# Kernel optimization log

Measured on AMD Instinct MI355X. Metric: run time of the kernel, lower is better.

The kernel has to match this reference:

```python
"""One layer of a hybrid decoder trunk: parallel DSA-style sparse attention and RWKV-7 time-mixing branches with a Griffin-style gated merge, then a SwiGLU FFN, a Gemma-3n-style per-layer embedding, and a final RMSNorm.

Inputs:
  x         (BATCH, SEQ, D_MODEL) float32  residual stream
  p         (DEPTH, BATCH, SEQ, D_PLE) float32  per-layer input embeddings
  positions (BATCH, SEQ) int32  rotary positions
  plus all learned parameters, each stacked with a leading DEPTH axis.
Output: (BATCH, SEQ, D_MODEL).
"""
import jax, jax.numpy as jnp
from jax import lax

D_MODEL = 4096
BATCH = 2
SEQ = 8192
DEPTH = 1

N_HEADS_A = 16
HEAD_DIM_A = 128
N_KV_A = 4
D_A = N_HEADS_A * HEAD_DIM_A
KV_DIM = N_KV_A * HEAD_DIM_A
N_HEADS_IDX = 16
HEAD_DIM_IDX = 128
D_IDX_Q = N_HEADS_IDX * HEAD_DIM_IDX
TOPK_MAX = 256
Q_BLOCK = 128
ROPE_THETA = 10000.0
HEAD_DIM_B = 64
D_B = 2048
N_HEADS_B = D_B // HEAD_DIM_B
LORA_DECAY = 96
LORA_A = 96
LORA_GATE = 256
GN_EPS = 64e-5
IN_SIZES = (D_A, KV_DIM, KV_DIM, D_IDX_Q, HEAD_DIM_IDX, N_HEADS_IDX, D_B, D_B, D_B)
D_IN = D_A + 2 * KV_DIM + D_IDX_Q + HEAD_DIM_IDX + N_HEADS_IDX + 3 * D_B
D_FF = ((8 * D_MODEL // 3 + 255) // 256) * 256
D_PLE = 256
RMS_EPS = 1e-6


def _rms(x):
    x32 = x.astype(jnp.float32)
    return (x32 * lax.rsqrt(jnp.mean(x32 * x32, axis=-1, keepdims=True) + RMS_EPS)).astype(x.dtype)


def rmsnorm(x, g):
    return _rms(x) * g


def rope(t, positions):
    d = t.shape[-1]
    inv_freq = ROPE_THETA ** (-jnp.arange(0, d, 2, dtype=jnp.float32) / d)
    ang = positions.astype(jnp.float32)[..., None] * inv_freq
    cos = jnp.cos(ang)[:, :, None, :].astype(t.dtype)
    sin = jnp.sin(ang)[:, :, None, :].astype(t.dtype)
    t1, t2 = t[..., : d // 2], t[..., d // 2:]
    return jnp.concatenate([t1 * cos - t2 * sin, t1 * sin + t2 * cos], axis=-1)


def token_shift(t):
    return jnp.pad(t, ((0, 0), (1, 0), (0, 0)))[:, :-1]


def split_in(proj):
    outs, start = [], 0
    for size in IN_SIZES:
        outs.append(proj[..., start:start + size])
        start += size
    return outs


def dsa_attention(q, k, v, q_idx, k_idx, w_idx):
    """q: (B,S,H,hd); k,v: (B,S,G,hd); q_idx: (B,S,HI,dI); k_idx: (B,S,dI); w_idx: (B,S,HI).
    Indexer I[t,s] = sum_h w[t,h] relu(q_idx[t,h].k_idx[s]); each query keeps top-k causal keys,
    gathers them and runs softmax attention over the gathered set only. Returns (B,S,D_A)."""
    B, S = q.shape[0], q.shape[1]
    topk = min(TOPK_MAX, S // 4)
    nb = S // Q_BLOCK
    key_pos = jnp.arange(S)

    def to_blocks(t):
        return jnp.moveaxis(t.reshape((B, nb, Q_BLOCK) + t.shape[2:]), 1, 0)

    def one_block(args):
        blk, q_blk, qi_blk, wi_blk = args
        q_pos = blk * Q_BLOCK + jnp.arange(Q_BLOCK)
        causal = key_pos[None, :] <= q_pos[:, None]
        logits = jnp.einsum('bqhd,bsd->bqhs', qi_blk, k_idx) * (HEAD_DIM_IDX ** -0.5)
        score = jnp.einsum('bqh,bqhs->bqs', wi_blk, jax.nn.relu(logits)).astype(jnp.float32)
        score = jnp.where(causal[None], score, -jnp.inf)
        _, idx = lax.top_k(score, topk)
        k_sel = jax.vmap(lambda kk, ii: kk[ii])(k, idx)
        v_sel = jax.vmap(lambda vv, ii: vv[ii])(v, idx)
        qg = q_blk.reshape(B, Q_BLOCK, N_KV_A, N_HEADS_A // N_KV_A, HEAD_DIM_A)
        s = jnp.einsum('bqgnd,bqkgd->bqgnk', qg, k_sel).astype(jnp.float32) * (HEAD_DIM_A ** -0.5)
        valid = idx <= q_pos[None, :, None]
        s = jnp.where(valid[:, :, None, None, :], s, -jnp.inf)
        prob = jax.nn.softmax(s, axis=-1).astype(v.dtype)
        o = jnp.einsum('bqgnk,bqkgd->bqgnd', prob, v_sel)
        return o.reshape(B, Q_BLOCK, D_A)

    out = lax.map(one_block, (jnp.arange(nb), to_blocks(q), to_blocks(q_idx), to_blocks(w_idx)))
    return jnp.moveaxis(out, 0, 1).reshape(B, S, D_A)


def rwkv7_time_mix(xn, r, k, v, mu_rkv, mu_wag, w0, w1, w2, a0, a1, a2, g1, g2,
                   k_k, k_a, r_k, ln_w, ln_b):
    """RWKV-7 time mixing. xn: (B,S,D); r,k,v: (B,S,D_B) from the combined projection. Returns (B,S,D_B)."""
    B, S, _ = xn.shape
    dt = xn.dtype
    r = r + (token_shift(r) - r) * mu_rkv[0]
    k = k + (token_shift(k) - k) * mu_rkv[1]
    v = v + (token_shift(v) - v) * mu_rkv[2]
    xx = token_shift(xn) - xn
    xw = xn + xx * mu_wag[0]
    xa = xn + xx * mu_wag[1]
    xg = xn + xx * mu_wag[2]
    w = -jax.nn.softplus(-(w0 + jnp.tanh(xw @ w1) @ w2)) - 0.5
    decay = jnp.exp(-jnp.exp(w.astype(jnp.float32)))
    a = jax.nn.sigmoid(a0 + (xa @ a1) @ a2)
    g = jax.nn.sigmoid(xg @ g1) @ g2
    kk = (k * k_k).astype(jnp.float32).reshape(B, S, N_HEADS_B, HEAD_DIM_B)
    kk = kk / jnp.maximum(jnp.linalg.norm(kk, axis=-1, keepdims=True), 1e-12)
    k = k * (1.0 + (a - 1.0) * k_a)

    def heads(t):
        return jnp.moveaxis(t.astype(jnp.float32).reshape(B, S, N_HEADS_B, HEAD_DIM_B), 1, 0)

    a_h = a.astype(jnp.float32).reshape(B, S, N_HEADS_B, HEAD_DIM_B)
    xs = (heads(r), heads(decay), heads(k), heads(v),
          jnp.moveaxis(-kk, 1, 0), jnp.moveaxis(kk * a_h, 1, 0))

    def step(state, inp):
        r_t, w_t, k_t, v_t, a_t, b_t = inp
        sa = jnp.einsum('bhij,bhj->bhi', state, a_t)
        state = (state * w_t[:, :, None, :] + sa[..., None] * b_t[:, :, None, :]
                 + v_t[..., None] * k_t[:, :, None, :])
        return state, jnp.einsum('bhij,bhj->bhi', state, r_t)

    state0 = jnp.zeros((B, N_HEADS_B, HEAD_DIM_B, HEAD_DIM_B), jnp.float32)
    _, y = lax.scan(step, state0, xs)
    y = jnp.moveaxis(y, 0, 1)
    mu = jnp.mean(y, axis=-1, keepdims=True)
    var = jnp.mean(jnp.square(y - mu), axis=-1, keepdims=True)
    y = ((y - mu) * lax.rsqrt(var + GN_EPS)).reshape(B, S, D_B).astype(dt) * ln_w + ln_b
    rh = r.reshape(B, S, N_HEADS_B, HEAD_DIM_B)
    kh = k.reshape(B, S, N_HEADS_B, HEAD_DIM_B)
    vh = v.reshape(B, S, N_HEADS_B, HEAD_DIM_B)
    bonus = jnp.sum(rh * kh * r_k, axis=-1, keepdims=True) * vh
    return (y + bonus.reshape(B, S, D_B)) * g


def setup_inputs(seed: int = 0) -> dict:
    key = jax.random.key(seed)
    ks = jax.random.split(key, 40)
    L, D = DEPTH, D_MODEL

    def nrm(k, shape, scale):
        return jax.random.normal(k, shape, jnp.float32) * scale

    def uni(k, shape):
        return jax.random.uniform(k, shape, jnp.float32)

    return {
        "x": nrm(ks[0], (BATCH, SEQ, D), 1.0),
        "p": nrm(ks[1], (L, BATCH, SEQ, D_PLE), 1.0),
        "positions": jnp.broadcast_to(jnp.arange(SEQ, dtype=jnp.int32), (BATCH, SEQ)),
        "norm_mix": 1.0 + nrm(ks[2], (L, D), 0.02),
        "w_in": nrm(ks[3], (L, D, D_IN), D ** -0.5),
        "mu_rkv": uni(ks[4], (L, 3, D_B)),
        "mu_wag": uni(ks[5], (L, 3, D)),
        "w0": nrm(ks[6], (L, D_B), 0.5),
        "w1": nrm(ks[7], (L, D, LORA_DECAY), D ** -0.5),
        "w2": nrm(ks[8], (L, LORA_DECAY, D_B), 0.1 * LORA_DECAY ** -0.5),
        "a0": nrm(ks[9], (L, D_B), 0.1),
        "a1": nrm(ks[10], (L, D, LORA_A), D ** -0.5),
        "a2": nrm(ks[11], (L, LORA_A, D_B), 0.1 * LORA_A ** -0.5),
        "g1": nrm(ks[12], (L, D, LORA_GATE), D ** -0.5),
        "g2": nrm(ks[13], (L, LORA_GATE, D_B), LORA_GATE ** -0.5),
        "k_k": 0.85 + nrm(ks[14], (L, D_B), 0.02),
        "k_a": 1.0 + nrm(ks[15], (L, D_B), 0.02),
        "r_k": nrm(ks[16], (L, N_HEADS_B, HEAD_DIM_B), 0.05),
        "ln_w": 1.0 + nrm(ks[17], (L, D_B), 0.02),
        "ln_b": nrm(ks[18], (L, D_B), 0.02),
        "w_pa": nrm(ks[19], (L, D_A, D), D_A ** -0.5),
        "w_pb": nrm(ks[20], (L, D_B, D), D_B ** -0.5),
        "w_gate": nrm(ks[21], (L, D, 2 * D), D ** -0.5),
        "b_gate": nrm(ks[22], (L, 2 * D), 0.02),
        "w_o": nrm(ks[23], (L, D, D), D ** -0.5),
        "norm_ffn": 1.0 + nrm(ks[24], (L, D), 0.02),
        "w_ffn1": nrm(ks[25], (L, D, D_FF), D ** -0.5),
        "w_ffn3": nrm(ks[26], (L, D, D_FF), D ** -0.5),
        "w_ffn2": nrm(ks[27], (L, D_FF, D), D_FF ** -0.5),
        "w_ple_gate": nrm(ks[28], (L, D, D), D ** -0.5),
        "w_ple": nrm(ks[29], (L, D_PLE, D), D_PLE ** -0.5),
        "norm_final": 1.0 + nrm(ks[30], (D,), 0.02),
    }


def reference(x, p, positions, norm_mix, w_in, mu_rkv, mu_wag, w0, w1, w2, a0, a1, a2,
              g1, g2, k_k, k_a, r_k, ln_w, ln_b, w_pa, w_pb, w_gate, b_gate, w_o,
              norm_ffn, w_ffn1, w_ffn3, w_ffn2, w_ple_gate, w_ple, norm_final):
    B, S, _ = x.shape
    h = x
    for i in range(DEPTH):
        xn = rmsnorm(h, norm_mix[i])
        q, k, v, qi, ki, wi, rb, kb, vb = split_in(xn @ w_in[i])
        q = rope(q.reshape(B, S, N_HEADS_A, HEAD_DIM_A), positions)
        k = rope(k.reshape(B, S, N_KV_A, HEAD_DIM_A), positions)
        v = v.reshape(B, S, N_KV_A, HEAD_DIM_A)
        qi = rope(qi.reshape(B, S, N_HEADS_IDX, HEAD_DIM_IDX), positions)
        ki = rope(ki[:, :, None, :], positions)[:, :, 0, :]
        wi = wi * (N_HEADS_IDX ** -0.5)
        y_a = dsa_attention(q, k, v, qi, ki, wi) @ w_pa[i]
        y_b = rwkv7_time_mix(xn, rb, kb, vb, mu_rkv[i], mu_wag[i], w0[i], w1[i], w2[i],
                             a0[i], a1[i], a2[i], g1[i], g2[i], k_k[i], k_a[i], r_k[i],
                             ln_w[i], ln_b[i]) @ w_pb[i]
        gates = jax.nn.sigmoid(xn @ w_gate[i] + b_gate[i])
        g_a, g_b = gates[..., :D_MODEL], gates[..., D_MODEL:]
        h = h + (g_a * y_a + g_b * y_b) @ w_o[i]
        xf = rmsnorm(h, norm_ffn[i])
        h = h + (jax.nn.silu(xf @ w_ffn1[i]) * (xf @ w_ffn3[i])) @ w_ffn2[i]
        h = h + jax.nn.sigmoid(_rms(h) @ w_ple_gate[i]) * (p[i] @ w_ple[i])
    return rmsnorm(h, norm_final)
```

## Files before the change

kernel.hip:

```cpp
#include <hip/hip_runtime.h>
#include <cstdio>
#include <cstdint>
__device__ __forceinline__ int lane_opaque() { int l; asm volatile("v_mbcnt_lo_u32_b32 %0, -1, 0\n\tv_mbcnt_hi_u32_b32 %0, -1, %0" : "=v"(l)); return l; }

namespace pg8 {
#define PG8_LAS __attribute__((address_space(3)))
typedef unsigned short bf16_t;
typedef short bf16x8 __attribute__((ext_vector_type(8)));
typedef float f32x4 __attribute__((ext_vector_type(4)));
typedef unsigned u32x4 __attribute__((ext_vector_type(4)));
constexpr int BM = 256, BK = 64, HALF = 128, HTB = HALF * BK * 2  , STAGE_BYTES = 8 * HTB, NXCD = 8, WGM = 8;

__host__ __device__ __forceinline__ int lds_byte(int r, int c) { const int st = (r >> 4) * 2 + (c >> 5), rr = r & 15, cc = c & 31, ob = rr * 64 + cc * 2; return st * 1024 + (ob ^ (((ob >> 9) & 1) << 5)); }
__host__ __device__ __forceinline__ void stage_rc(int b, int& R, int& C) { const int st = b / 1024, sb = b % 1024, swz = sb ^ (((sb >> 9) & 1) << 5); R = (st >> 1) * 16 + swz / 64; C = (st & 1) * 32 + (swz % 64) / 2; }
__host__ __device__ __forceinline__ int perm32(int rho) { const int n = rho >> 4, i = rho & 15; return 8 * (i >> 2) + 4 * n + (i & 3); }

struct Unit { int pm, pn; };
struct Gemm { const bf16_t* A; const bf16_t* Bt; int M, N, K; };

struct StaticOrder {
    int nM, nN, nwg, G, c;
    __host__ __device__ void init(int M, int N, int G_, int c_) { nM = M / BM; nN = N / BM; nwg = nM * nN; G = G_; c = c_; }
    __host__ __device__ bool next(int i, Unit& u) const {
        const long L = (long)i * G + c; if (L >= nwg) return false;
        int wgid = (int)L; { const int q = nwg / NXCD, r = nwg % NXCD, xcd = wgid % NXCD, off = wgid / NXCD; wgid = (xcd < r ? xcd * (q + 1) : r * (q + 1) + (xcd - r) * q) + off; }
        const int nig = WGM * nN, gid = wgid / nig, fm = gid * WGM, gsz = (nM - fm) < WGM ? (nM - fm) : WGM;
        u.pm = fm + ((wgid % nig) % gsz); u.pn = (wgid % nig) / gsz; return true;
    }
    __device__ __forceinline__ void a_ready(const Unit&) const {}
    __device__ __forceinline__ void done(const Unit&) const {}
};
__device__ __forceinline__ unsigned cvt_pk_bf16(float lo, float hi) { unsigned r; asm volatile("v_cvt_pk_bf16_f32 %0, %1, %2" : "=v"(r) : "v"(lo), "v"(hi)); return r; }
template <class Epi, class Sched, bool ALIGN_EPI = false, bool SP2 = false>
__device__ __forceinline__ void gemm_phase(PG8_LAS unsigned char* lds, const Gemm g, const Sched& S, const Epi& E, const int wid) {
    const int lane = lane_opaque(), tid = wid * 64 + lane, wr = wid >> 2, wc = wid & 3, fr = lane & 15, fq = lane >> 4;
    const int K = g.K, nt = K / BK;
    unsigned voffA[2], voffB[2];
#pragma unroll
    for (int i = 0; i < 2; ++i) { int R, C; stage_rc(tid * 16 + i * 8192, R, C); const int Rb = Epi::PERM ? ((R & ~31) + perm32(R & 31)) : R;
        voffA[i] = (unsigned)(R * K + C) * 2u; voffB[i] = (unsigned)(Rb * K + C) * 2u; }
    const size_t kstep = (size_t)(BK * 2);
    const size_t hstep = (size_t)HALF * K * 2;
    const size_t tstep = 2 * hstep;
    const unsigned ldsw = (unsigned)wid * 1024u;
    const int aoff = lds_byte(wr * 64 + fr, fq * 8), boff = lds_byte(wc * 32 + fr, fq * 8);
#define PG8_SA(b, h) (((b) * 2 + (h)) * HTB)
#define PG8_SB(b, h) ((4 + (b) * 2 + (h)) * HTB)
#define PG8_STAGE(bufoff, gbase, voff) do { _Pragma("unroll") for (int _i = 0; _i < 2; ++_i) \
        __builtin_amdgcn_global_load_lds((const unsigned*)((const char*)(gbase) + (voff)[_i]), (PG8_LAS unsigned*)(lds + (bufoff) + ldsw + _i * 8192), 16, 0, 0); } while (0)
#define PG8_LDA(dst, b, h) do { _Pragma("unroll") for (int m = 0; m < 4; ++m) _Pragma("unroll") for (int k = 0; k < 2; ++k) dst[m][k] = *(const PG8_LAS bf16x8*)(lds + PG8_SA(b, h) + aoff + m * 2048 + k * 1024); } while (0)
#define PG8_LDB(dst, b, h) do { _Pragma("unroll") for (int n = 0; n < 2; ++n) _Pragma("unroll") for (int k = 0; k < 2; ++k) dst[n][k] = *(const PG8_LAS bf16x8*)(lds + PG8_SB(b, h) + boff + n * 2048 + k * 1024); } while (0)
#define PG8_MMA(ai, bj, At, Bt) do { __builtin_amdgcn_s_setprio(1); _Pragma("unroll") for (int m = 0; m < 4; ++m) _Pragma("unroll") for (int n = 0; n < 2; ++n) _Pragma("unroll") for (int k = 0; k < 2; ++k) \
        acc[ai][bj][m][n] = __builtin_amdgcn_mfma_f32_16x16x32_bf16(Bt[n][k], At[m][k], acc[ai][bj][m][n], 0, 0, 0); __builtin_amdgcn_s_setprio(0); } while (0)
#define PG8_WAIT_V(n) asm volatile("s_waitcnt vmcnt(" #n ")" ::: "memory")
#define PG8_WAIT_L(n) asm volatile("s_waitcnt lgkmcnt(" #n ")" ::: "memory")
#define PG8_BAR __builtin_amdgcn_s_barrier()
#define PG8_SCHED __builtin_amdgcn_sched_barrier(0)
    Unit cur, nxt; int ui = 0;
    if (!S.next(0, cur)) return;
    f32x4 acc[2][2][4][2];
#pragma unroll
    for (int a = 0; a < 2; ++a)
#pragma unroll
        for (int b = 0; b < 2; ++b)
#pragma unroll
            for (int m = 0; m < 4; ++m)
#pragma unroll
                for (int n = 0; n < 2; ++n) acc[a][b][m][n] = (f32x4){0.f, 0.f, 0.f, 0.f};
    bf16x8 At[4][2], B0[2][2], B1[2][2];
    const char* cA = (const char*)g.A + (size_t)cur.pm * tstep; const char* cB = (const char*)g.Bt + (size_t)cur.pn * tstep;
    S.a_ready(cur);
    if constexpr (SP2) {
        PG8_STAGE(PG8_SB(0, 0), cB, voffB); PG8_STAGE(PG8_SB(0, 1), cB + hstep, voffB); PG8_STAGE(PG8_SA(0, 0), cA, voffA); PG8_STAGE(PG8_SA(0, 1), cA + hstep, voffA);
        if (wr == 1) PG8_BAR;
        PG8_WAIT_V(2); PG8_BAR;
        PG8_STAGE(PG8_SB(1, 0), cB + kstep, voffB); PG8_STAGE(PG8_SA(1, 0), cA + kstep, voffA); PG8_STAGE(PG8_SB(1, 1), cB + hstep + kstep, voffB);
        PG8_WAIT_V(6); PG8_BAR;
    } else {
        PG8_STAGE(PG8_SB(0, 0), cB, voffB); PG8_STAGE(PG8_SA(0, 0), cA, voffA); PG8_STAGE(PG8_SB(0, 1), cB + hstep, voffB); PG8_STAGE(PG8_SA(0, 1), cA + hstep, voffA);
        if (wr == 1) PG8_BAR;
        PG8_WAIT_V(4); PG8_BAR;
        PG8_STAGE(PG8_SB(1, 0), cB + kstep, voffB); PG8_STAGE(PG8_SA(1, 0), cA + kstep, voffA); PG8_STAGE(PG8_SB(1, 1), cB + hstep + kstep, voffB);
        PG8_WAIT_V(6); PG8_BAR;
    }
    for (;;) {
        const bool has_next = S.next(ui + 1, nxt);
        const char* nA = has_next ? (const char*)g.A + (size_t)nxt.pm * tstep : cA; const char* nB = has_next ? (const char*)g.Bt + (size_t)nxt.pn * tstep : cB;
        for (int t = 0; t < nt; t += 2) {
            const bool last = (t == nt - 2);
            const char* a1 = cA + (size_t)(t + 1) * kstep;
            const char* a2 = last ? nA : cA + (size_t)(t + 2) * kstep; const char* b2 = last ? nB : cB + (size_t)(t + 2) * kstep;
            const char* a3 = a2 + kstep; const char* b3 = b2 + kstep;
            if (last && has_next) S.a_ready(nxt);
            if constexpr (SP2) {
            PG8_LDB(B0, 0, 0); PG8_LDB(B1, 0, 1); PG8_SCHED; PG8_LDA(At, 0, 0); PG8_STAGE(PG8_SA(1, 1), a1 + hstep, voffA);
            PG8_WAIT_V(8); PG8_WAIT_L(0); PG8_BAR; PG8_MMA(0, 0, At, B0); PG8_MMA(0, 1, At, B1); PG8_BAR; PG8_SCHED;
            PG8_LDA(At, 0, 1); PG8_STAGE(PG8_SB(0, 0), b2, voffB); PG8_STAGE(PG8_SB(0, 1), b2 + hstep, voffB); PG8_STAGE(PG8_SA(0, 0), a2, voffA);
            PG8_WAIT_V(8); PG8_WAIT_L(0); PG8_BAR; PG8_MMA(1, 0, At, B0); PG8_MMA(1, 1, At, B1); PG8_BAR; PG8_SCHED;
            PG8_LDB(B0, 1, 0); PG8_LDB(B1, 1, 1); PG8_SCHED; PG8_LDA(At, 1, 0); PG8_STAGE(PG8_SA(0, 1), a2 + hstep, voffA);
            PG8_WAIT_V(8); PG8_WAIT_L(0); PG8_BAR; PG8_MMA(0, 0, At, B0); PG8_MMA(0, 1, At, B1); PG8_BAR; PG8_SCHED;
            PG8_LDA(At, 1, 1); PG8_STAGE(PG8_SB(1, 0), b3, voffB); PG8_STAGE(PG8_SB(1, 1), b3 + hstep, voffB); PG8_STAGE(PG8_SA(1, 0), a3, voffA);
            PG8_WAIT_V(8); PG8_WAIT_L(0); PG8_BAR; PG8_MMA(1, 0, At, B0); PG8_MMA(1, 1, At, B1); PG8_BAR; PG8_SCHED;
            } else {
            PG8_LDB(B0, 0, 0); PG8_SCHED; PG8_LDA(At, 0, 0); PG8_STAGE(PG8_SA(1, 1), a1 + hstep, voffA);
            PG8_WAIT_L(8); PG8_BAR; PG8_WAIT_L(0); PG8_MMA(0, 0, At, B0); PG8_BAR; PG8_SCHED;
            PG8_LDB(B1, 0, 1); PG8_STAGE(PG8_SB(0, 0), b2, voffB);
            PG8_BAR; PG8_WAIT_L(0); PG8_MMA(0, 1, At, B1); PG8_BAR;
            PG8_LDA(At, 0, 1); PG8_STAGE(PG8_SA(0, 0), a2, voffA);
            PG8_BAR; PG8_WAIT_L(0); PG8_MMA(1, 0, At, B0); PG8_BAR; PG8_SCHED;
            PG8_STAGE(PG8_SB(0, 1), b2 + hstep, voffB);
            PG8_WAIT_V(6); PG8_BAR; PG8_MMA(1, 1, At, B1); PG8_BAR;
            PG8_LDB(B0, 1, 0); PG8_SCHED; PG8_LDA(At, 1, 0); PG8_STAGE(PG8_SA(0, 1), a2 + hstep, voffA);
            PG8_WAIT_L(8); PG8_BAR; PG8_WAIT_L(0); PG8_MMA(0, 0, At, B0); PG8_BAR; PG8_SCHED;
            PG8_LDB(B1, 1, 1); PG8_STAGE(PG8_SB(1, 0), b3, voffB);
            PG8_BAR; PG8_WAIT_L(0); PG8_MMA(0, 1, At, B1); PG8_BAR;
            PG8_LDA(At, 1, 1); PG8_STAGE(PG8_SA(1, 0), a3, voffA);
            PG8_BAR; PG8_WAIT_L(0); PG8_MMA(1, 0, At, B0); PG8_BAR; PG8_SCHED;
            PG8_STAGE(PG8_SB(1, 1), b3 + hstep, voffB);
            PG8_WAIT_V(6); PG8_BAR; PG8_MMA(1, 1, At, B1); PG8_BAR;
            }
        }
        if constexpr (ALIGN_EPI) { if (wr == 0) PG8_BAR; }
        if constexpr (!Epi::AFTER_DRAIN) { E(acc, cur, wr, wc, fr, fq); S.done(cur); }
        if (!has_next) break;
        if (!Epi::CHAIN || !E.keep(cur)) {
#pragma unroll
        for (int a = 0; a < 2; ++a)
#pragma unroll
            for (int b = 0; b < 2; ++b)
#pragma unroll
                for (int m = 0; m < 4; ++m)
#pragma unroll
                    for (int n = 0; n < 2; ++n) acc[a][b][m][n] = (f32x4){0.f, 0.f, 0.f, 0.f};
        }
        cur = nxt; cA = nA; cB = nB; ++ui;
        if constexpr (ALIGN_EPI) { if (wr == 1) PG8_BAR; }
    }
    PG8_WAIT_V(0);
    if constexpr (!ALIGN_EPI) { if (wr == 0) PG8_BAR; }
    PG8_BAR;
    if constexpr (Epi::AFTER_DRAIN) { E.fused(acc, cur, wr, wc, fr, fq, lds, wid, lane); S.done(cur); }
#undef PG8_SA
#undef PG8_SB
#undef PG8_STAGE
#undef PG8_LDA
#undef PG8_LDB
#undef PG8_MMA
#undef PG8_WAIT_V
#undef PG8_WAIT_L
#undef PG8_BAR
#undef PG8_SCHED
}
}

#define LAS __attribute__((address_space(3)))
#define XB_TMO      128
#define XB_XCNT(j)  (256  + 64 * (j))
#define XB_XSUB(j)  (1280 + 64 * (j))
#define XB_XGEN(j)  (2304 + 64 * (j))
#define XB_TOP      3328
#define XB_TOPGEN   3392
#define XCD_BAR_WORDS 3456
#define XB_SPIN_CAP (1u << 18)

__device__ __forceinline__ unsigned xb_ld(unsigned* p)              { return __hip_atomic_load(p, __ATOMIC_RELAXED, __HIP_MEMORY_SCOPE_AGENT); }
__device__ __forceinline__ unsigned xb_add(unsigned* p, unsigned v) { return __hip_atomic_fetch_add(p, v, __ATOMIC_RELAXED, __HIP_MEMORY_SCOPE_AGENT); }
__device__ __forceinline__ unsigned xb_xcc_id() { return (unsigned)__builtin_amdgcn_s_getreg((3 << 11) | 20) & 0xFu; }
#define XB_SPIN(cond, bar) do { unsigned _sp = 0; while (cond) { __builtin_amdgcn_s_sleep(1); \
    if ((++_sp & 255u) == 0u) { if (xb_ld(&(bar)[XB_TMO])) break; if (_sp > XB_SPIN_CAP) { atomicAdd(&(bar)[XB_TMO], 1u); break; } } } } while (0)

struct XcdBarrier {
    unsigned* bar; unsigned x;
    volatile LAS unsigned* st;
};

__device__ __forceinline__ XcdBarrier xcd_barrier_post(unsigned* bar, volatile LAS unsigned* st, const bool leader  ) {
    XcdBarrier b; b.bar = bar; b.x = xb_xcc_id(); b.st = st;
    if (leader) (void)xb_add(&bar[XB_XCNT(b.x)], 1u);
    return b;
}
__device__ __forceinline__ void xcd_barrier_complete(unsigned* bar, unsigned x, unsigned& nloc, unsigned& nx) {
    const unsigned G = gridDim.x * gridDim.y * gridDim.z;
    unsigned sum, cnt, mine, sp = 0u;
    for (;;) {
        sum = 0u; cnt = 0u; mine = 0u;
#pragma unroll
        for (unsigned j = 0; j < 16; ++j) { const unsigned c = xb_ld(&bar[XB_XCNT(j)]); sum += c; cnt += (c > 0u) ? 1u : 0u; mine = (j == x) ? c : mine; }
        if (sum == G) break;
        __builtin_amdgcn_s_sleep(1);
        if ((++sp & 255u) == 0u) { if (xb_ld(&bar[XB_TMO])) break; if (sp > XB_SPIN_CAP) { atomicAdd(&bar[XB_TMO], 1u); break; } }
    }
    nloc = mine > 0u ? mine : 1u; nx = cnt > 0u ? cnt : 1u;
}

__device__ __forceinline__ void xcd_barrier(const XcdBarrier& b, const bool leader  ) {
    asm volatile("s_waitcnt vmcnt(0)" ::: "memory");
    __syncthreads();
    if (leader) {
        unsigned* bar = b.bar;
        __builtin_amdgcn_s_waitcnt(0);
        unsigned nloc = b.st[0], nx = b.st[1];
        if (nloc == 0u) { xcd_barrier_complete(bar, b.x, nloc, nx); b.st[0] = nloc; b.st[1] = nx; }
        const unsigned old = xb_add(&bar[XB_XSUB(b.x)], 1u);
        const unsigned gen = old / nloc;
        if (old + 1u == (gen + 1u) * nloc) {
            __builtin_amdgcn_fence(__ATOMIC_RELEASE, "agent");
            asm volatile("s_waitcnt vmcnt(0)" ::: "memory");
            const unsigned og = xb_add(&bar[XB_TOP], 1u);
            const unsigned tg = og / nx;
            if (og + 1u == (tg + 1u) * nx) xb_add(&bar[XB_TOPGEN], 1u);
            else XB_SPIN(xb_ld(&bar[XB_TOPGEN]) == tg, bar);
            __builtin_amdgcn_fence(__ATOMIC_ACQUIRE, "agent");
            xb_add(&bar[XB_XGEN(b.x)], 1u);
            asm volatile("s_waitcnt vmcnt(0)" ::: "memory");
        } else {
            XB_SPIN(xb_ld(&bar[XB_XGEN(b.x)]) == gen, bar);
            __builtin_amdgcn_fence(__ATOMIC_ACQUIRE, "agent");
            asm volatile("s_waitcnt vmcnt(0)" ::: "memory");
        }
    }
    __syncthreads();
}

constexpr int BATCH = 2, SEQ = 8192, M = BATCH * SEQ, D = 4096;
constexpr int DA = 2048, KVD = 512, DIQ = 2048, HDI = 128, NHI = 16, DB = 2048, NHB = 32, HDB = 64;
constexpr int DIN = 11408, DFF = 11008, DPLE = 256, TOPK = 256;
constexpr int NCAT = 81 * 256;
constexpr int N13 = 2 * DFF;
constexpr int LORA_LD = 1024;
constexpr float RMS_EPS = 1e-6f, GN_EPS = 64e-5f;

#define GAS __attribute__((address_space(1)))
typedef unsigned short bf16;
typedef unsigned v4u __attribute__((ext_vector_type(4)));
typedef unsigned v2u __attribute__((ext_vector_type(2)));
typedef float f32x4 __attribute__((ext_vector_type(4)));
typedef float f32x16 __attribute__((ext_vector_type(16)));
typedef float f32x2 __attribute__((ext_vector_type(2)));
typedef short bf16x8 __attribute__((ext_vector_type(8)));
typedef GAS unsigned gu32;
#define RLX_AGENT __ATOMIC_RELAXED, __HIP_MEMORY_SCOPE_AGENT
#define LDS_WAIT() asm volatile("s_waitcnt lgkmcnt(0)" ::: "memory")
#define VM_WAIT() asm volatile("s_waitcnt vmcnt(0)" ::: "memory")
#define DI __device__ __forceinline__

DI unsigned f2bf(float f) { unsigned u = __builtin_bit_cast(unsigned, f); return (u + 0x7fffu + ((u >> 16) & 1u)) >> 16; }
DI unsigned pk2(float lo, float hi) { return f2bf(lo) | (f2bf(hi) << 16); }
DI float bf_lo(unsigned w) { return __builtin_bit_cast(float, w << 16); }
DI float bf_hi(unsigned w) { return __builtin_bit_cast(float, w & 0xffff0000u); }
DI float bf2f(bf16 h) { return __builtin_bit_cast(float, ((unsigned)h) << 16); }
DI float sigmoidf_(float z) { return 1.0f / (1.0f + __expf(-z)); }
DI float wave_sum(float v) {
#pragma unroll
    for (int o = 1; o < 64; o <<= 1) v += __shfl_xor(v, o);
    return v;
}

namespace epi {
using pg8::Unit; using pg8::BM; using pg8::HALF; using pg8::cvt_pk_bf16;
typedef pg8::f32x4 f4;
DI v4u pack8(const f4& a, const f4& b) { v4u w; w.x = cvt_pk_bf16(a[0], a[1]); w.y = cvt_pk_bf16(a[2], a[3]); w.z = cvt_pk_bf16(b[0], b[1]); w.w = cvt_pk_bf16(b[2], b[3]); return w; }
DI void unpack8(const v4u& w, f4& a, f4& b) { a[0] = bf_lo(w.x); a[1] = bf_hi(w.x); a[2] = bf_lo(w.y); a[3] = bf_hi(w.y); b[0] = bf_lo(w.z); b[1] = bf_hi(w.z); b[2] = bf_lo(w.w); b[3] = bf_hi(w.w); }

struct InProj {
    static constexpr bool PERM = true, AFTER_DRAIN = false, CHAIN = false;
    bf16 *q, *k, *v, *qi, *ki, *rb, *kb, *vb, *lora, *gates; float* wi;
    const float *rstd, *rcos, *rsin;
    DI bool keep(const Unit&) const { return false; }
    DI void operator()(f4 (&acc)[2][2][4][2], const Unit& u, int wr, int wc, int fr, int fq) const {
        { const int ln_ = lane_opaque(); fr = ln_ & 15; fq = ln_ >> 4; }
        const int pn = u.pn, row0 = u.pm * BM + wr * 64 + fr;
        int kind = 0, ld, cb; bf16* dst;
        if (pn < 8)       { kind = 1; dst = q;  ld = DA;  cb = pn * 256; }
        else if (pn < 10) { kind = 1; dst = k;  ld = KVD; cb = (pn - 8) * 256; }
        else if (pn < 12) { dst = v;  ld = KVD; cb = (pn - 10) * 256; }
        else if (pn < 20) { kind = 1; dst = qi; ld = DIQ; cb = (pn - 12) * 256; }
        else if (pn == 20){ kind = 2; dst = ki; ld = HDI; cb = 0; }
        else if (pn < 29) { dst = rb; ld = DB; cb = (pn - 21) * 256; }
        else if (pn < 37) { dst = kb; ld = DB; cb = (pn - 29) * 256; }
        else if (pn < 45) { dst = vb; ld = DB; cb = (pn - 37) * 256; }
        else if (pn < 49) { dst = lora; ld = LORA_LD; cb = (pn - 45) * 256; }
        else              { dst = gates; ld = 2 * D; cb = (pn - 49) * 256; }
        if (kind == 0) {
#pragma unroll
            for (int ai = 0; ai < 2; ++ai)
#pragma unroll
                for (int m = 0; m < 4; ++m) { const int row = row0 + ai * HALF + m * 16; const float rs = rstd[row];
#pragma unroll
                    for (int bj = 0; bj < 2; ++bj) *(v4u*)(dst + (size_t)row * ld + cb + bj * HALF + wc * 32 + 8 * fq) = pack8(acc[ai][bj][m][0] * rs, acc[ai][bj][m][1] * rs); }
        } else if (kind == 1 || wc < 2) {
            const int hb = cb + (wc >> 1) * 128, dd0 = (wc & 1) * 32 + 8 * fq;
#pragma unroll
            for (int ai = 0; ai < 2; ++ai)
#pragma unroll
                for (int m = 0; m < 4; ++m) { const int row = row0 + ai * HALF + m * 16; const float rs = rstd[row];
                    const f4 c0 = *(const f4*)(rcos + (size_t)row * 64 + dd0), c1 = *(const f4*)(rcos + (size_t)row * 64 + dd0 + 4);
                    const f4 s0 = *(const f4*)(rsin + (size_t)row * 64 + dd0), s1 = *(const f4*)(rsin + (size_t)row * 64 + dd0 + 4);
                    const f4 a0 = acc[ai][0][m][0] * rs, a1 = acc[ai][0][m][1] * rs, b0 = acc[ai][1][m][0] * rs, b1 = acc[ai][1][m][1] * rs;
                    bf16* p = dst + (size_t)row * ld + hb + dd0;
                    *(v4u*)(p)      = pack8(a0 * c0 - b0 * s0, a1 * c1 - b1 * s1);
                    *(v4u*)(p + 64) = pack8(a0 * s0 + b0 * c0, a1 * s1 + b1 * c1); }
        } else if (wc == 2 && fq < 2) {
#pragma unroll
            for (int ai = 0; ai < 2; ++ai)
#pragma unroll
                for (int m = 0; m < 4; ++m) { const int row = row0 + ai * HALF + m * 16; const float rs = rstd[row] * 0.25f;
                    *(f4*)(wi + (size_t)row * 16 + 8 * fq) = acc[ai][0][m][0] * rs; *(f4*)(wi + (size_t)row * 16 + 8 * fq + 4) = acc[ai][0][m][1] * rs; }
        }
    }
};

struct LoraUp {
    static constexpr bool PERM = true, AFTER_DRAIN = false, CHAIN = false;
    float* decay; bf16 *aout, *gout; const float *w0, *a0;
    DI bool keep(const Unit&) const { return false; }
    DI void operator()(f4 (&acc)[2][2][4][2], const Unit& u, int wr, int wc, int fr, int fq) const {
        { const int ln_ = lane_opaque(); fr = ln_ & 15; fq = ln_ >> 4; }
        const int which = u.pm >> 6, row0 = (u.pm & 63) * BM + wr * 64 + fr, col0 = (u.pn & 7) * BM + wc * 32 + 8 * fq;
        if (which == 0) {
#pragma unroll
            for (int bj = 0; bj < 2; ++bj) { const int col = col0 + bj * HALF; const f4 z0 = *(const f4*)(w0 + col), z1 = *(const f4*)(w0 + col + 4);
#pragma unroll
                for (int ai = 0; ai < 2; ++ai)
#pragma unroll
                    for (int m = 0; m < 4; ++m) { const size_t off = (size_t)(row0 + ai * HALF + m * 16) * DB + col;
                        f4 x0 = acc[ai][bj][m][0] + z0, x1 = acc[ai][bj][m][1] + z1;
#pragma unroll
                        for (int e = 0; e < 4; ++e) { x0[e] = __expf(-0.6065306597126334f * sigmoidf_(x0[e])); x1[e] = __expf(-0.6065306597126334f * sigmoidf_(x1[e])); }
                        *(f4*)(decay + off) = x0; *(f4*)(decay + off + 4) = x1;
                        asm volatile("" ::: "memory"); } }
        } else if (which == 1) {
#pragma unroll
            for (int bj = 0; bj < 2; ++bj) { const int col = col0 + bj * HALF; const f4 z0 = *(const f4*)(a0 + col), z1 = *(const f4*)(a0 + col + 4);
#pragma unroll
                for (int ai = 0; ai < 2; ++ai)
#pragma unroll
                    for (int m = 0; m < 4; ++m) { const size_t off = (size_t)(row0 + ai * HALF + m * 16) * DB + col;
                        f4 x0 = acc[ai][bj][m][0] + z0, x1 = acc[ai][bj][m][1] + z1;
#pragma unroll
                        for (int e = 0; e < 4; ++e) { x0[e] = sigmoidf_(x0[e]); x1[e] = sigmoidf_(x1[e]); }
                        *(v4u*)(aout + off) = pack8(x0, x1);
                        asm volatile("" ::: "memory"); } }
        } else {
#pragma unroll
            for (int bj = 0; bj < 2; ++bj)
#pragma unroll
                for (int ai = 0; ai < 2; ++ai)
#pragma unroll
                    for (int m = 0; m < 4; ++m) *(v4u*)(gout + (size_t)(row0 + ai * HALF + m * 16) * DB + col0 + bj * HALF) = pack8(acc[ai][bj][m][0], acc[ai][bj][m][1]);
        }
    }
};

struct GateMix {
    static constexpr bool PERM = true, AFTER_DRAIN = false, CHAIN = true;
    const bf16* gates; const float* bgate; bf16* mout;
    DI bool keep(const Unit& u) const { return u.pm < 64; }
    DI void operator()(f4 (&acc)[2][2][4][2], const Unit& u, int wr, int wc, int fr, int fq) const {
        { const int ln_ = lane_opaque(); fr = ln_ & 15; fq = ln_ >> 4; }
        const int which = u.pm >> 6, row0 = (u.pm & 63) * BM + wr * 64 + fr, col0 = (u.pn & 15) * BM + wc * 32 + 8 * fq;
#pragma unroll
        for (int bj = 0; bj < 2; ++bj) { const int col = col0 + bj * HALF;
            const f4 ba0 = *(const f4*)(bgate + col), ba1 = *(const f4*)(bgate + col + 4), bb0 = *(const f4*)(bgate + D + col), bb1 = *(const f4*)(bgate + D + col + 4);
#pragma unroll
            for (int ai = 0; ai < 2; ++ai)
#pragma unroll
                for (int m = 0; m < 4; ++m) { const int row = row0 + ai * HALF + m * 16;
                    f4 zb0, zb1; unpack8(*(const v4u*)(gates + (size_t)row * (2 * D) + D + col), zb0, zb1); zb0 += bb0; zb1 += bb1;
                    if (which == 0) {
                        f4 za0, za1; unpack8(*(const v4u*)(gates + (size_t)row * (2 * D) + col), za0, za1); za0 += ba0; za1 += ba1;
#pragma unroll
                        for (int e = 0; e < 4; ++e) {
                            acc[ai][bj][m][0][e] *= (1.0f + __expf(-zb0[e])) / (1.0f + __expf(-za0[e]));
                            acc[ai][bj][m][1][e] *= (1.0f + __expf(-zb1[e])) / (1.0f + __expf(-za1[e])); }
                    } else {
                        f4 o0, o1;
#pragma unroll
                        for (int e = 0; e < 4; ++e) { o0[e] = acc[ai][bj][m][0][e] * sigmoidf_(zb0[e]); o1[e] = acc[ai][bj][m][1][e] * sigmoidf_(zb1[e]); }
                        *(v4u*)(mout + (size_t)row * D + col) = pack8(o0, o1);
                    } } }
    }
};

struct Resid {
    static constexpr bool PERM = true, AFTER_DRAIN = false, CHAIN = false;
    const float* base; float* out; bf16* outb; float* ss;
    DI bool keep(const Unit&) const { return false; }
    DI void operator()(f4 (&acc)[2][2][4][2], const Unit& u, int wr, int wc, int fr, int fq) const {
        { const int ln_ = lane_opaque(); fr = ln_ & 15; fq = ln_ >> 4; }
        const int row0 = u.pm * BM + wr * 64 + fr, col0 = u.pn * BM + wc * 32 + 8 * fq;
#pragma unroll
        for (int ai = 0; ai < 2; ++ai)
#pragma unroll
            for (int m = 0; m < 4; ++m) { const int row = row0 + ai * HALF + m * 16; float s = 0.f;
#pragma unroll
                for (int bj = 0; bj < 2; ++bj) { const size_t off = (size_t)row * D + col0 + bj * HALF;
                    const f4 h0 = *(const f4*)(base + off) + acc[ai][bj][m][0], h1 = *(const f4*)(base + off + 4) + acc[ai][bj][m][1];
                    *(f4*)(out + off) = h0; *(f4*)(out + off + 4) = h1; *(v4u*)(outb + off) = pack8(h0, h1);
                    s += (h0[0] * h0[0] + h0[1] * h0[1]) + (h0[2] * h0[2] + h0[3] * h0[3]) + (h1[0] * h1[0] + h1[1] * h1[1]) + (h1[2] * h1[2] + h1[3] * h1[3]); }
                s += __shfl_xor(s, 16); s += __shfl_xor(s, 32);
                if (fq == 0) atomicAdd(ss + row, s); }
    }
};

struct FfnUp {
    static constexpr bool PERM = true, AFTER_DRAIN = false, CHAIN = false;
    const float* ss; bf16* uout;
    DI bool keep(const Unit&) const { return false; }
    DI void operator()(f4 (&acc)[2][2][4][2], const Unit& u, int wr, int wc, int fr, int fq) const {
        { const int ln_ = lane_opaque(); fr = ln_ & 15; fq = ln_ >> 4; }
        const int row0 = u.pm * BM + wr * 64 + fr, col0 = u.pn * HALF + wc * 32 + 8 * fq;
#pragma unroll
        for (int ai = 0; ai < 2; ++ai)
#pragma unroll
            for (int m = 0; m < 4; ++m) { const int row = row0 + ai * HALF + m * 16; const float r = __builtin_amdgcn_rsqf(ss[row] * (1.0f / D) + RMS_EPS);
                f4 o0, o1;
#pragma unroll
                for (int e = 0; e < 4; ++e) { const float a0 = acc[ai][0][m][0][e] * r, a1 = acc[ai][0][m][1][e] * r;
                    o0[e] = a0 * sigmoidf_(a0) * (acc[ai][1][m][0][e] * r); o1[e] = a1 * sigmoidf_(a1) * (acc[ai][1][m][1][e] * r); }
                *(v4u*)(uout + (size_t)row * DFF + col0) = pack8(o0, o1); }
    }
};

struct StoreBf {
    static constexpr bool PERM = true, AFTER_DRAIN = false, CHAIN = false;
    bf16* o; int ld;
    DI bool keep(const Unit&) const { return false; }
    DI void operator()(f4 (&acc)[2][2][4][2], const Unit& u, int wr, int wc, int fr, int fq) const {
        { const int ln_ = lane_opaque(); fr = ln_ & 15; fq = ln_ >> 4; }
        const int row0 = u.pm * BM + wr * 64 + fr, col0 = u.pn * BM + wc * 32 + 8 * fq;
#pragma unroll
        for (int ai = 0; ai < 2; ++ai)
#pragma unroll
            for (int m = 0; m < 4; ++m)
#pragma unroll
                for (int bj = 0; bj < 2; ++bj) *(v4u*)(o + (size_t)(row0 + ai * HALF + m * 16) * ld + col0 + bj * HALF) = pack8(acc[ai][bj][m][0], acc[ai][bj][m][1]);
    }
};

struct PleGate {
    static constexpr bool PERM = true, AFTER_DRAIN = false, CHAIN = false;
    float* h; const bf16* pp; const float* ss_in; float* ss_out;
    DI bool keep(const Unit&) const { return false; }
    DI void operator()(f4 (&acc)[2][2][4][2], const Unit& u, int wr, int wc, int fr, int fq) const {
        { const int ln_ = lane_opaque(); fr = ln_ & 15; fq = ln_ >> 4; }
        const int row0 = u.pm * BM + wr * 64 + fr, col0 = u.pn * BM + wc * 32 + 8 * fq;
#pragma unroll
        for (int ai = 0; ai < 2; ++ai)
#pragma unroll
            for (int m = 0; m < 4; ++m) { const int row = row0 + ai * HALF + m * 16; const float r = __builtin_amdgcn_rsqf(ss_in[row] * (1.0f / D) + RMS_EPS); float s = 0.f;
#pragma unroll
                for (int bj = 0; bj < 2; ++bj) { const size_t off = (size_t)row * D + col0 + bj * HALF;
                    f4 p0, p1; unpack8(*(const v4u*)(pp + off), p0, p1);
                    f4 h0 = *(const f4*)(h + off), h1 = *(const f4*)(h + off + 4);
#pragma unroll
                    for (int e = 0; e < 4; ++e) { h0[e] += sigmoidf_(acc[ai][bj][m][0][e] * r) * p0[e]; h1[e] += sigmoidf_(acc[ai][bj][m][1][e] * r) * p1[e]; }
                    *(f4*)(h + off) = h0; *(f4*)(h + off + 4) = h1;
                    s += (h0[0] * h0[0] + h0[1] * h0[1]) + (h0[2] * h0[2] + h0[3] * h0[3]) + (h1[0] * h1[0] + h1[1] * h1[1]) + (h1[2] * h1[2] + h1[3] * h1[3]); }
                s += __shfl_xor(s, 16); s += __shfl_xor(s, 32);
                if (fq == 0) atomicAdd(ss_out + row, s); }
    }
};

struct Stack3Order {
    int G, c;
    DI bool next(int i, Unit& u) const { const int L = i * G + c; if (L >= 1536) return false; const int which = L >> 9, r = L & 511; u.pm = which * 64 + (r & 63); u.pn = which * 8 + (r >> 6); return true; }
    DI void a_ready(const Unit&) const {}
    DI void done(const Unit&) const {}
};
struct ChainOrder {
    pg8::StaticOrder so;
    DI bool next(int i, Unit& u) const { Unit t; if (!so.next(i >> 1, t)) return false; const int which = i & 1; u.pm = which * 64 + t.pm; u.pn = which * 16 + t.pn; return true; }
    DI void a_ready(const Unit&) const {}
    DI void done(const Unit&) const {}
};
}

constexpr size_t MiB = 1u << 20;
constexpr size_t WS_CTL = 0, CTL_ZERO_BYTES = 1 * MiB;
constexpr int CW_TMO = 0, CW_BAR = 4096;
constexpr size_t SS1_OFF = 256 * 1024, SS2_OFF = 320 * 1024, SS3_OFF = 384 * 1024;
constexpr size_t WS_RSTDX = 1 * MiB;
constexpr size_t WS_BONUS = 2 * MiB;
constexpr size_t WS_RCOS = 4 * MiB, WS_RSIN = 8 * MiB;
constexpr size_t WS_WI = 12 * MiB;
constexpr size_t WS_PB = 13 * MiB;
constexpr size_t WS_WPAB = 24 * MiB;
constexpr size_t WS_WO = 56 * MiB, WS_WPG = 88 * MiB;
constexpr size_t WS_WPLE = 120 * MiB;
constexpr size_t WS_WL2 = 122 * MiB;
constexpr size_t WS_R1 = 126 * MiB;
constexpr size_t WS_WCAT = 126 * MiB;
constexpr size_t WS_XB = 288 * MiB;
constexpr size_t WS_SCORE = 126 * MiB;
constexpr size_t WS_IDX = 382 * MiB;
constexpr size_t WS_DECAY = 126 * MiB;
constexpr size_t WS_AOUT = 254 * MiB;
constexpr size_t WS_ALORA = 382 * MiB;
constexpr size_t WS_W13 = 126 * MiB;
constexpr size_t WS_W2 = 298 * MiB;
constexpr size_t WS_Q = 416 * MiB, WS_K = 480 * MiB, WS_V = 496 * MiB, WS_QI = 512 * MiB, WS_KI = 576 * MiB;
constexpr size_t WS_RB = 580 * MiB, WS_KB = 644 * MiB, WS_VB = 708 * MiB, WS_LORA = 772 * MiB, WS_GATES = 804 * MiB;
constexpr size_t WS_Y = 416 * MiB;
constexpr size_t WS_MIX = 416 * MiB;
constexpr size_t WS_H1B = 544 * MiB;
constexpr size_t WS_U = 672 * MiB;
constexpr size_t WS_H2B = 416 * MiB;
constexpr size_t WS_PP = 544 * MiB;
constexpr size_t WS_AO = 1060 * MiB;
constexpr size_t WS_GOUT = 1188 * MiB;
constexpr size_t WS_END = 1252 * MiB;

constexpr int RING_OFF = 0, RING_BYTES = 131072;
constexpr int LDSCTL_OFF = RING_BYTES, MISC_OFF = LDSCTL_OFF + 320;
constexpr int LDS_BYTES = 147456;
constexpr int NWAVES = 8;

struct Args {
    const float* in[32]; float* out; unsigned char* ws; int ph_lo, ph_hi;
};
enum { I_X = 0, I_P, I_POS, I_NORM_MIX, I_W_IN, I_MU_RKV, I_MU_WAG, I_W0, I_W1, I_W2, I_A0, I_A1, I_A2, I_G1, I_G2, I_KK, I_KA, I_RK, I_LNW, I_LNB,
       I_WPA, I_WPB, I_WGATE, I_BGATE, I_WO, I_NORM_FFN, I_WFFN1, I_WFFN3, I_WFFN2, I_WPLEG, I_WPLE, I_NORM_FINAL };

struct TrSrc { const float* p; int ld, col0, nvalid, kvalid; const float* ksc; const float* mu; int mumode; };
DI void tr_item(const TrSrc& s, bf16* WT, int dK, int n0, int k0, LAS float* scr, int lane) {
    const int nn = lane & 31;
#pragma unroll 8
    for (int i = 0; i < 32; ++i) { const int kk = 2 * i + (lane >> 5), k = k0 + kk; float v = 0.f;
        if (nn < s.nvalid && k < s.kvalid) { v = s.p[(size_t)k * s.ld + s.col0 + nn]; if (s.ksc) v *= s.ksc[k];
            if (s.mumode == 1) v *= (1.0f - s.mu[k]); else if (s.mumode == 2) v *= s.mu[k]; }
        scr[kk * 33 + nn] = v; }
    LDS_WAIT(); asm volatile("" ::: "memory");
    const int c = lane & 7;
#pragma unroll
    for (int j = 0; j < 4; ++j) { const int n = (lane >> 3) + 8 * j; const LAS float* t = scr + (8 * c) * 33 + n;
        v4u o; o.x = pk2(t[0 * 33], t[1 * 33]); o.y = pk2(t[2 * 33], t[3 * 33]); o.z = pk2(t[4 * 33], t[5 * 33]); o.w = pk2(t[6 * 33], t[7 * 33]);
        *(GAS v4u*)(WT + (size_t)(n0 + n) * dK + k0 + 8 * c) = o; }
    LDS_WAIT(); asm volatile("" ::: "memory");
}
DI TrSrc src_wcat(const float* const* in, int n0) {
    TrSrc s; s.p = in[I_W_IN]; s.ld = DIN; s.col0 = 0; s.nvalid = 32; s.kvalid = D; s.ksc = in[I_NORM_MIX]; s.mu = nullptr; s.mumode = 0;
    const int tile = n0 >> 8, p = n0 & 255, bj = p >> 7, x = p & 127;
    if (tile < 8)        s.col0 = 0    + (2 * tile + (x >> 6)) * 128 + 64 * bj + (x & 63);
    else if (tile < 10)  s.col0 = 2048 + (2 * (tile - 8) + (x >> 6)) * 128 + 64 * bj + (x & 63);
    else if (tile < 12)  s.col0 = 2560 + (tile - 10) * 256 + p;
    else if (tile < 20)  s.col0 = 3072 + (2 * (tile - 12) + (x >> 6)) * 128 + 64 * bj + (x & 63);
    else if (tile == 20) { if (x < 64) s.col0 = 5120 + 64 * bj + x; else if (bj == 0 && x == 64) { s.col0 = 5248; s.nvalid = 16; } else s.nvalid = 0; }
    else if (tile < 45)  s.col0 = 5264 + (tile - 21) * 256 + p;
    else if (tile < 49)  { const int c = (tile - 45) * 256 + p;
        if (c < 96)       { s.p = in[I_W1]; s.ld = 96;  s.col0 = c;       s.mu = in[I_MU_WAG];         s.mumode = 1; }
        else if (c < 192) { s.p = in[I_A1]; s.ld = 96;  s.col0 = c - 96;  s.mu = in[I_MU_WAG] + D;     s.mumode = 1; }
        else if (c < 448) { s.p = in[I_G1]; s.ld = 256; s.col0 = c - 192; s.mu = in[I_MU_WAG] + 2 * D; s.mumode = 1; }
        else if (c < 544) { s.p = in[I_W1]; s.ld = 96;  s.col0 = c - 448; s.mu = in[I_MU_WAG];         s.mumode = 2; }
        else if (c < 640) { s.p = in[I_A1]; s.ld = 96;  s.col0 = c - 544; s.mu = in[I_MU_WAG] + D;     s.mumode = 2; }
        else if (c < 896) { s.p = in[I_G1]; s.ld = 256; s.col0 = c - 640; s.mu = in[I_MU_WAG] + 2 * D; s.mumode = 2; }
        else s.nvalid = 0; }
    else { s.p = in[I_WGATE]; s.ld = 2 * D; s.col0 = (tile - 49) * 256 + p; }
    return s;
}
DI TrSrc src_plain(const float* p, int ld, int col0, int kvalid, const float* ksc) { TrSrc s; s.p = p; s.ld = ld; s.col0 = col0; s.nvalid = 32; s.kvalid = kvalid; s.ksc = ksc; s.mu = nullptr; s.mumode = 0; return s; }

DI void convert_set_a(const float* const* in, unsigned char* ws, LAS float* scr, int gw, int NGW, int lane) {
    constexpr int I0 = (NCAT / 32) * (D / 64);
    constexpr int I1 = (D / 32) * (DA / 64);
    constexpr int I3 = (D / 32) * (D / 64);
    constexpr int I5 = (D / 32) * (DPLE / 64);
    constexpr int I6 = (DB / 32) * (256 / 64);
    constexpr int NITEMS = I0 + 2 * I1 + 2 * I3 + I5 + 3 * I6;
    for (int it = gw; it < NITEMS; it += NGW) {
        int r = it;
        if (r < I0) { const int nblk = NCAT / 32, kb = r / nblk, nb = r % nblk; tr_item(src_wcat(in, 32 * nb), (bf16*)(ws + WS_WCAT), D, 32 * nb, 64 * kb, scr, lane); continue; } r -= I0;
        if (r < 2 * I1) { const int w = r / I1; r -= w * I1; const int nblk = D / 32, kb = r / nblk, nb = r % nblk;
            tr_item(src_plain(in[w ? I_WPB : I_WPA], D, 32 * nb, DA, nullptr), (bf16*)(ws + WS_WPAB) + (size_t)w * D * DA, DA, 32 * nb, 64 * kb, scr, lane); continue; } r -= 2 * I1;
        if (r < 2 * I3) { const int w = r / I3; r -= w * I3; const int nblk = D / 32, kb = r / nblk, nb = r % nblk;
            tr_item(src_plain(in[w ? I_WPLEG : I_WO], D, 32 * nb, D, nullptr), (bf16*)(ws + (w ? WS_WPG : WS_WO)), D, 32 * nb, 64 * kb, scr, lane); continue; } r -= 2 * I3;
        if (r < I5) { const int nblk = D / 32, kb = r / nblk, nb = r % nblk; tr_item(src_plain(in[I_WPLE], D, 32 * nb, DPLE, nullptr), (bf16*)(ws + WS_WPLE), DPLE, 32 * nb, 64 * kb, scr, lane); continue; } r -= I5;
        { const int w = r / I6; r -= w * I6; const int nblk = DB / 32, kb = r / nblk, nb = r % nblk;
          tr_item(src_plain(in[w == 0 ? I_W2 : (w == 1 ? I_A2 : I_G2)], DB, 32 * nb, w == 2 ? 256 : 96, nullptr), (bf16*)(ws + WS_WL2) + (size_t)w * DB * 256, 256, 32 * nb, 64 * kb, scr, lane); }
    }
}
DI void convert_set_b(const float* const* in, unsigned char* ws, LAS float* scr, int gw, int NGW, int lane) {
    constexpr int I0 = (N13 / 32) * (D / 64), I1 = (D / 32) * (DFF / 64);
    for (int it = gw; it < I0 + I1; it += NGW) {
        int r = it;
        if (r < I0) { const int nblk = N13 / 32, kb = r / nblk, nb = r % nblk, n0 = 32 * nb, tile = n0 >> 8, p = n0 & 255;
            tr_item(src_plain(in[(p >> 7) ? I_WFFN3 : I_WFFN1], DFF, tile * 128 + (p & 127), D, in[I_NORM_FFN]), (bf16*)(ws + WS_W13), D, n0, 64 * kb, scr, lane); continue; } r -= I0;
        { const int nblk = D / 32, kb = r / nblk, nb = r % nblk; tr_item(src_plain(in[I_WFFN2], D, 32 * nb, DFF, nullptr), (bf16*)(ws + WS_W2), DFF, 32 * nb, 64 * kb, scr, lane); }
    }
}
DI void prologue_rows(const float* const* in, unsigned char* ws, int gw, int NGW, int lane) {
    const float* x = in[I_X]; bf16* xb = (bf16*)(ws + WS_XB); float* rstd = (float*)(ws + WS_RSTDX);
    for (int m = gw; m < M; m += NGW) {
        const GAS f32x4* xr = (const GAS f32x4*)(x + (size_t)m * D) + lane; GAS v2u* o = (GAS v2u*)(xb + (size_t)m * D) + lane; float s = 0.f;
#pragma unroll 4
        for (int j = 0; j < 16; ++j) { const f32x4 v = xr[64 * j]; s += (v.x * v.x + v.y * v.y) + (v.z * v.z + v.w * v.w); v2u w; w.x = pk2(v.x, v.y); w.y = pk2(v.z, v.w); o[64 * j] = w; }
        s = wave_sum(s);
        if (lane == 0) rstd[m] = 1.0f / sqrtf(s * (1.0f / D) + RMS_EPS);
    }
    const int* pos = (const int*)in[I_POS]; float* rc = (float*)(ws + WS_RCOS); float* rsn = (float*)(ws + WS_RSIN);
    for (int e = gw * 64 + lane; e < M * 64; e += NGW * 64) {
        const int m = e >> 6, i = e & 63; double inv = 1.0; for (int j = 0; j < i; ++j) inv *= 0.8659643233600653523;
        const double ang = (double)pos[m] * inv;
        const double qd = __builtin_rint(ang * 0.63661977236758134308); const int qi = (int)((long long)qd & 3);
        double r = __builtin_fma(-qd, 1.5707963267948965580, ang); r = __builtin_fma(-qd, 6.1232339957367658860e-17, r);
        const double r2 = r * r;
        const double sn = r * (1.0 + r2 * (-1.0 / 6 + r2 * (1.0 / 120 + r2 * (-1.0 / 5040 + r2 * (1.0 / 362880 + r2 * (-1.0 / 39916800 + r2 * (1.0 / 6227020800.0)))))));
        const double cs = 1.0 + r2 * (-0.5 + r2 * (1.0 / 24 + r2 * (-1.0 / 720 + r2 * (1.0 / 40320 + r2 * (-1.0 / 3628800 + r2 * (1.0 / 479001600.0 + r2 * (-1.0 / 87178291200.0)))))));
        const double c4 = (qi == 0) ? cs : (qi == 1) ? -sn : (qi == 2) ? -cs : sn;
        const double s4 = (qi == 0) ? sn : (qi == 1) ? cs : (qi == 2) ? -sn : -cs;
        rc[e] = (float)c4; rsn[e] = (float)s4;
    }
    const float* p = in[I_P]; bf16* pb = (bf16*)(ws + WS_PB);
    for (int e = gw * 64 + lane; e < M * DPLE / 4; e += NGW * 64) { const f32x4 v = ((const GAS f32x4*)p)[e]; v2u w; w.x = pk2(v.x, v.y); w.y = pk2(v.z, v.w); ((GAS v2u*)pb)[e] = w; }
}
DI void build_alora(unsigned char* ws, int gtid, int NT) {
    const bf16* L = (const bf16*)(ws + WS_LORA); bf16* A = (bf16*)(ws + WS_ALORA);
    for (int e = gtid; e < 3 * M * 32; e += NT) {
        const int which = e / (M * 32), r = e - which * (M * 32), m = r >> 5, j0 = (r & 31) * 8;
        f32x4 o0 = {0.f, 0.f, 0.f, 0.f}, o1 = o0;
        const int width = which == 2 ? 256 : 96, ca = which == 0 ? 0 : (which == 1 ? 96 : 192), cbb = which == 0 ? 448 : (which == 1 ? 544 : 640);
        if (j0 < width) {
            f32x4 c0, c1, p0 = {0.f, 0.f, 0.f, 0.f}, p1 = p0;
            epi::unpack8(*(const v4u*)(L + (size_t)m * LORA_LD + ca + j0), c0, c1);
            if ((m & (SEQ - 1)) != 0) epi::unpack8(*(const v4u*)(L + (size_t)(m - 1) * LORA_LD + cbb + j0), p0, p1);
            o0 = c0 + p0; o1 = c1 + p1;
            if (which == 0) {
#pragma unroll
                for (int t = 0; t < 4; ++t) { o0[t] = 1.0f - 2.0f / (__expf(2.0f * o0[t]) + 1.0f); o1[t] = 1.0f - 2.0f / (__expf(2.0f * o1[t]) + 1.0f); } }
            if (which == 2) {
#pragma unroll
                for (int t = 0; t < 4; ++t) { o0[t] = sigmoidf_(o0[t]); o1[t] = sigmoidf_(o1[t]); } }
        }
        *(v4u*)(A + ((size_t)which * M + m) * 256 + j0) = epi::pack8(o0, o1);
    }
}

constexpr int IDX_TS = 272;
constexpr int IDX_TILE_BYTES = 64 * IDX_TS;
constexpr int IDX_HIST_OFF = 2 * IDX_TILE_BYTES;

DI unsigned fkey(float f) { unsigned u = __builtin_bit_cast(unsigned, f); if (u == 0x80000000u) u = 0u; return (u & 0x80000000u) ? ~u : (u | 0x80000000u); }

DI void indexer_unit(unsigned char* ws, LAS unsigned char* lds, int b, int blk, float* scratch, int wave) {
    const int lane = lane_opaque(), tid = wave * 64 + lane;
    const bf16* qi = (const bf16*)(ws + WS_QI); const bf16* ki = (const bf16*)(ws + WS_KI); const float* wi = (const float*)(ws + WS_WI);
    const int t0 = blk * 32, mrow0 = b * SEQ + t0;
    const int r = lane & 31, kh = lane >> 5, aq = (r >> 2) & 1, ah = (r & 3) + 4 * (r >> 3);
    bf16x8 af[2][8]; f32x4 wg[2][4];
#pragma unroll
    for (int rt = 0; rt < 2; ++rt) {
        const bf16* src = qi + (size_t)(mrow0 + 4 * wave + 2 * rt + aq) * DIQ + ah * HDI + 8 * kh;
#pragma unroll
        for (int ks = 0; ks < 8; ++ks) af[rt][ks] = *(const bf16x8*)(src + 16 * ks);
        const float* wsrc = wi + (size_t)(mrow0 + 4 * wave + 2 * rt + kh) * NHI;
#pragma unroll
        for (int j = 0; j < 4; ++j) wg[rt][j] = *(const f32x4*)(wsrc + 4 * j) * 0.08838834764831845f;
    }
    const int nk = (t0 + 32 + 63) >> 6;
    const int lkey = tid >> 3, lpart = tid & 7;
    const bf16* kbase = ki + (size_t)(b * SEQ) * HDI;
    v4u st0, st1;
    { const v4u* g = (const v4u*)(kbase + (size_t)lkey * HDI + lpart * 16); st0 = g[0]; st1 = g[1]; }
    __syncthreads();
    { LAS v4u* d = (LAS v4u*)(lds + lkey * IDX_TS + lpart * 32); d[0] = st0; d[1] = st1; }
    __syncthreads();
    for (int kt = 0; kt < nk; ++kt) {
        if (kt + 1 < nk) { const v4u* g = (const v4u*)(kbase + (size_t)((kt + 1) * 64 + lkey) * HDI + lpart * 16); st0 = g[0]; st1 = g[1]; }
        const LAS unsigned char* tb = lds + (kt & 1) * IDX_TILE_BYTES;
#pragma unroll
        for (int ct = 0; ct < 2; ++ct) {
            bf16x8 bfr[8];
#pragma unroll
            for (int ks = 0; ks < 8; ++ks) bfr[ks] = *(const LAS bf16x8*)(tb + (32 * ct + r) * IDX_TS + (16 * ks + 8 * kh) * 2);
#pragma unroll
            for (int rt = 0; rt < 2; ++rt) {
                f32x16 c;
#pragma unroll
                for (int j = 0; j < 16; ++j) c[j] = 0.f;
#pragma unroll
                for (int ks = 0; ks < 8; ++ks) c = __builtin_amdgcn_mfma_f32_32x32x16_bf16(af[rt][ks], bfr[ks], c, 0, 0, 0);
                float s = 0.f;
#pragma unroll
                for (int j = 0; j < 16; ++j) s += wg[rt][j >> 2][j & 3] * fmaxf(c[j], 0.f);
                scratch[(size_t)(4 * wave + 2 * rt + kh) * SEQ + kt * 64 + 32 * ct + r] = s;
            }
        }
        if (kt + 1 < nk) { LAS v4u* d = (LAS v4u*)(lds + ((kt + 1) & 1) * IDX_TILE_BYTES + lkey * IDX_TS + lpart * 32); d[0] = st0; d[1] = st1; }
        __syncthreads();
    }
}

DI void select_unit(unsigned char* ws, LAS unsigned char* lds, int b, int blk, const float* scratch, int wave) {
    int* idx = (int*)(ws + WS_IDX);
    LAS unsigned* hist = (LAS unsigned*)(lds + IDX_HIST_OFF + wave * 1024);
    for (int qq = 0; qq < 4; ++qq) {
        const int lane = lane_opaque(); const unsigned long long lt_mask = (1ull << lane) - 1ull;
        const int ql = wave * 4 + qq, t = blk * 32 + ql, n = t + 1;
        const float* sc = scratch + (size_t)ql * SEQ; int* out = idx + (size_t)(b * SEQ + t) * TOPK;
        if (n <= TOPK) { for (int e = lane; e < TOPK; e += 64) out[e] = (e < n) ? e : 0; continue; }
        const int n4 = (n + 3) >> 2;
        v4u key[32];
#pragma unroll
        for (int j = 0; j < 32; ++j) { key[j] = (v4u){0u, 0u, 0u, 0u};
            if (64 * j < n4) { const int gi = 64 * j + lane; if (gi < n4) { const f32x4 v = *(const f32x4*)(sc + 4 * gi); const int e0 = 4 * gi;
                key[j].x = fkey(v[0]); key[j].y = (e0 + 1 < n) ? fkey(v[1]) : 0u; key[j].z = (e0 + 2 < n) ? fkey(v[2]) : 0u; key[j].w = (e0 + 3 < n) ? fkey(v[3]) : 0u; } } }
        unsigned prefix = 0u, pmask = 0u; int kk = TOPK;
        for (int pass = 0; pass < 4; ++pass) {
            const int shift = 24 - 8 * pass;
            hist[lane] = 0u; hist[lane + 64] = 0u; hist[lane + 128] = 0u; hist[lane + 192] = 0u;
#pragma unroll
            for (int j = 0; j < 32; ++j) if (64 * j < n4) {
#pragma unroll
                for (int c = 0; c < 4; ++c) { const unsigned u = key[j][c]; if ((u & pmask) == prefix) __hip_atomic_fetch_add(hist + ((u >> shift) & 255u), 1u, __ATOMIC_RELAXED, __HIP_MEMORY_SCOPE_WORKGROUP); } }
            LDS_WAIT(); asm volatile("" ::: "memory");
            const int c0 = (int)hist[4 * lane], c1 = (int)hist[4 * lane + 1], c2 = (int)hist[4 * lane + 2], c3 = (int)hist[4 * lane + 3];
            const int T = c0 + c1 + c2 + c3; int S = T;
#pragma unroll
            for (int o = 1; o < 64; o <<= 1) { const int v = __shfl_down(S, o); if (lane + o < 64) S += v; }
            const int E = S - T;
            const bool found = (E < kk) && (kk <= S);
            int d = 0, knew = 0;
            if (found) { int run = E;
                if (run + c3 >= kk) { d = 4 * lane + 3; knew = kk - run; } else { run += c3;
                if (run + c2 >= kk) { d = 4 * lane + 2; knew = kk - run; } else { run += c2;
                if (run + c1 >= kk) { d = 4 * lane + 1; knew = kk - run; } else { run += c1; d = 4 * lane; knew = kk - run; } } } }
            const unsigned long long fm = __ballot(found); const int src = fm ? (int)__builtin_ctzll(fm) : 0;
            d = __shfl(d, src); knew = __shfl(knew, src);
            prefix |= ((unsigned)d) << shift; pmask |= 0xffu << shift; kk = knew;
            asm volatile("" ::: "memory");
        }
        int pos = 0, eqt = 0;
#pragma unroll
        for (int j = 0; j < 32; ++j) if (64 * j < n4) {
            bool eq[4], gt[4]; unsigned long long em[4]; int eq_before = eqt;
#pragma unroll
            for (int c = 0; c < 4; ++c) { const unsigned u = key[j][c]; eq[c] = (u == prefix); gt[c] = (u > prefix); em[c] = __ballot(eq[c]); eq_before += __builtin_popcountll(em[c] & lt_mask); }
            bool take[4]; unsigned long long tm[4]; int tk_before = pos, run_eq = eq_before;
#pragma unroll
            for (int c = 0; c < 4; ++c) { take[c] = gt[c] || (eq[c] && run_eq < kk); run_eq += eq[c] ? 1 : 0; tm[c] = __ballot(take[c]); tk_before += __builtin_popcountll(tm[c] & lt_mask); }
            int slot = tk_before;
#pragma unroll
            for (int c = 0; c < 4; ++c) { if (take[c]) { if (slot < TOPK) out[slot] = 256 * j + 4 * lane + c; ++slot; } }
#pragma unroll
            for (int c = 0; c < 4; ++c) { pos += __builtin_popcountll(tm[c]); eqt += __builtin_popcountll(em[c]); }
        }
    }
}

DI void indexer_phase(unsigned char* ws, LAS unsigned char* lds, int wave) {
    float* scratch = (float*)(ws + WS_SCORE) + (size_t)blockIdx.x * 32 * SEQ;
    for (int pr = blockIdx.x; pr < 256; pr += gridDim.x) {
        const int b = pr >> 7, j = pr & 127;
        for (int half = 0; half < 2; ++half) { const int blk = half ? 255 - j : j;
            indexer_unit(ws, lds, b, blk, scratch, wave);
            VM_WAIT(); __syncthreads();
            select_unit(ws, lds, b, blk, scratch, wave);
            VM_WAIT(); __syncthreads(); }
    }
}

typedef int v4i __attribute__((ext_vector_type(4)));
DI void attn_phase(unsigned char* ws, LAS unsigned char* lds, int wave, int lane) {
    const bf16* q = (const bf16*)(ws + WS_Q); const bf16* kbuf = (const bf16*)(ws + WS_K); const bf16* vbuf = (const bf16*)(ws + WS_V);
    const int* idx = (const int*)(ws + WS_IDX); bf16* ao = (bf16*)(ws + WS_AO);
    LAS int* idl = (LAS int*)(lds + wave * 5120); LAS float* pl = (LAS float*)(lds + wave * 5120 + 1024);
    const int G = gridDim.x, bg = blockIdx.x & 7, b = bg >> 2, g = bg & 3;
    const int nw = ((G - bg + 7) >> 3) * NWAVES, wv = (blockIdx.x >> 3) * NWAVES + wave;
    const int kr = lane & 15, kq = lane >> 4;
    const int kg = lane >> 4, dg = lane & 15;
    const bf16* kbase = kbuf + (size_t)(b * SEQ) * KVD + g * 128 + 8 * kq;
    const bf16* vbase = vbuf + (size_t)(b * SEQ) * KVD + g * 128 + 8 * dg;
    for (int t = wv; t < SEQ; t += nw) {
        const int mq = b * SEQ + t, nvalid = (t + 1 < TOPK) ? t + 1 : TOPK;
#pragma unroll
        for (int c = 0; c < 4; ++c) idl[lane + 64 * c] = idx[(size_t)mq * TOPK + lane + 64 * c];
        bf16x8 qf[4];
#pragma unroll
        for (int ks = 0; ks < 4; ++ks) { if (kr < 4) qf[ks] = *(const bf16x8*)(q + (size_t)mq * DA + (4 * g + kr) * 128 + 32 * ks + 8 * kq); else qf[ks] = (bf16x8){0, 0, 0, 0, 0, 0, 0, 0}; }
        LDS_WAIT(); asm volatile("" ::: "memory");
        int kidx[16];
#pragma unroll
        for (int kt = 0; kt < 16; ++kt) kidx[kt] = idl[64 * (kr >> 2) + 4 * kt + (kr & 3)];
        f32x4 s[16];
#pragma unroll
        for (int grp = 0; grp < 4; ++grp) {
            bf16x8 kf[4][4];
#pragma unroll
            for (int j = 0; j < 4; ++j) { const bf16* kp = kbase + (size_t)kidx[4 * grp + j] * KVD;
#pragma unroll
                for (int ks = 0; ks < 4; ++ks) kf[j][ks] = *(const bf16x8*)(kp + 32 * ks); }
#pragma unroll
            for (int j = 0; j < 4; ++j) { f32x4 a = {0.f, 0.f, 0.f, 0.f};
#pragma unroll
                for (int ks = 0; ks < 4; ++ks) a = __builtin_amdgcn_mfma_f32_16x16x32_bf16(kf[j][ks], qf[ks], a, 0, 0, 0);
                s[4 * grp + j] = a; }
        }
        float mx = -3.0e38f;
#pragma unroll
        for (int kt = 0; kt < 16; ++kt)
#pragma unroll
            for (int e = 0; e < 4; ++e) { const bool ok = (64 * kq + 4 * kt + e) < nvalid; s[kt][e] = ok ? s[kt][e] * 0.08838834764831845f : -3.0e38f; mx = fmaxf(mx, s[kt][e]); }
        mx = fmaxf(mx, __shfl_xor(mx, 16)); mx = fmaxf(mx, __shfl_xor(mx, 32));
        float sum = 0.f;
#pragma unroll
        for (int kt = 0; kt < 16; ++kt)
#pragma unroll
            for (int e = 0; e < 4; ++e) { const bool ok = (64 * kq + 4 * kt + e) < nvalid; const float p = ok ? __expf(s[kt][e] - mx) : 0.f; s[kt][e] = p; sum += p; }
        sum += __shfl_xor(sum, 16); sum += __shfl_xor(sum, 32);
        const float inv = 1.0f / sum;
        if (kr < 4) {
#pragma unroll
            for (int kt = 0; kt < 16; ++kt) *(LAS f32x4*)(pl + kr * 256 + 64 * kq + 4 * kt) = s[kt] * inv; }
        LDS_WAIT(); asm volatile("" ::: "memory");
        f32x2 acc[4][4];
#pragma unroll
        for (int h = 0; h < 4; ++h)
#pragma unroll
            for (int d = 0; d < 4; ++d) acc[h][d] = (f32x2){0.f, 0.f};
#pragma unroll
        for (int ch = 0; ch < 4; ++ch) {
            v4i ix[4];
#pragma unroll
            for (int j = 0; j < 4; ++j) ix[j] = *(const LAS v4i*)(idl + 64 * kg + 16 * ch + 4 * j);
            v4u vv[16];
#pragma unroll
            for (int j = 0; j < 16; ++j) vv[j] = *(const v4u*)(vbase + (size_t)ix[j >> 2][j & 3] * KVD);
            f32x4 pp[4][4];
#pragma unroll
            for (int h = 0; h < 4; ++h)
#pragma unroll
                for (int j = 0; j < 4; ++j) pp[h][j] = *(const LAS f32x4*)(pl + h * 256 + 64 * kg + 16 * ch + 4 * j);
#pragma unroll
            for (int j = 0; j < 16; ++j) {
                const f32x2 v0 = {bf_lo(vv[j].x), bf_hi(vv[j].x)}, v1 = {bf_lo(vv[j].y), bf_hi(vv[j].y)}, v2 = {bf_lo(vv[j].z), bf_hi(vv[j].z)}, v3 = {bf_lo(vv[j].w), bf_hi(vv[j].w)};
#pragma unroll
                for (int h = 0; h < 4; ++h) { const float p = pp[h][j >> 2][j & 3]; const f32x2 p2 = {p, p};
                    acc[h][0] += p2 * v0; acc[h][1] += p2 * v1; acc[h][2] += p2 * v2; acc[h][3] += p2 * v3; }
            }
        }
#pragma unroll
        for (int h = 0; h < 4; ++h)
#pragma unroll
            for (int d = 0; d < 4; ++d) {
                acc[h][d][0] += __shfl_xor(acc[h][d][0], 16); acc[h][d][1] += __shfl_xor(acc[h][d][1], 16);
                acc[h][d][0] += __shfl_xor(acc[h][d][0], 32); acc[h][d][1] += __shfl_xor(acc[h][d][1], 32); }
        if (kg == 0) {
#pragma unroll
            for (int h = 0; h < 4; ++h) { v4u w; w.x = pk2(acc[h][0][0], acc[h][0][1]); w.y = pk2(acc[h][1][0], acc[h][1][1]); w.z = pk2(acc[h][2][0], acc[h][2][1]); w.w = pk2(acc[h][3][0], acc[h][3][1]);
                *(v4u*)(ao + (size_t)mq * DA + (4 * g + h) * 128 + 8 * dg) = w; } }
        LDS_WAIT(); asm volatile("" ::: "memory");
    }
}

constexpr int SC_STEPS = 32, SC_STEP_BYTES = 1344, SC_BUF_BYTES = SC_STEPS * SC_STEP_BYTES;
constexpr int SC_Y_OFF = 2 * SC_BUF_BYTES;

template <int CTRL> DI float dpp_add(float x) { return x + __builtin_bit_cast(float, __builtin_amdgcn_update_dpp(0, __builtin_bit_cast(int, x), CTRL, 0xf, 0xf, false)); }
DI float red16(float x) { x = dpp_add<0xB1>(x); x = dpp_add<0x4E>(x); x = dpp_add<0x141>(x); x = dpp_add<0x140>(x); return x; }

struct ScanRaw { v2u rc, rp, kc, kp, vc, vp, ac; f32x4 dc; };
struct ScanConst { f32x4 mu_r, mu_k, mu_v, kkw, kaw, rkw; };
DI f32x4 bf4(const v2u& w) { f32x4 r; r[0] = bf_lo(w.x); r[1] = bf_hi(w.x); r[2] = bf_lo(w.y); r[3] = bf_hi(w.y); return r; }

DI void scan_issue(ScanRaw& R, const unsigned char* ws, int b, int h, int t, int cg) {
    const bf16* rb = (const bf16*)(ws + WS_RB); const bf16* kb = (const bf16*)(ws + WS_KB); const bf16* vb = (const bf16*)(ws + WS_VB);
    const float* decay = (const float*)(ws + WS_DECAY); const bf16* av = (const bf16*)(ws + WS_AOUT);
    const size_t o = (size_t)(b * SEQ + t) * DB + h * HDB + 4 * cg;
    R.rc = *(const v2u*)(rb + o); R.kc = *(const v2u*)(kb + o); R.vc = *(const v2u*)(vb + o); R.dc = *(const f32x4*)(decay + o); R.ac = *(const v2u*)(av + o);
    if (t > 0) { R.rp = *(const v2u*)(rb + o - DB); R.kp = *(const v2u*)(kb + o - DB); R.vp = *(const v2u*)(vb + o - DB); }
    else { R.rp = (v2u){0u, 0u}; R.kp = (v2u){0u, 0u}; R.vp = (v2u){0u, 0u}; }
}
DI void scan_emit(const ScanRaw& R, const ScanConst& C, LAS float* sb, int cg, int qr, float* bonus_dst) {
    const f32x4 rc = bf4(R.rc), rp = bf4(R.rp), kc = bf4(R.kc), kp = bf4(R.kp), vc = bf4(R.vc), vp = bf4(R.vp), a = bf4(R.ac);
    const f32x4 r1 = rc + (rp - rc) * C.mu_r, k0 = kc + (kp - kc) * C.mu_k, v1 = vc + (vp - vc) * C.mu_v;
    const f32x4 kkv = k0 * C.kkw;
    const float nrm = sqrtf(red16((kkv[0] * kkv[0] + kkv[1] * kkv[1]) + (kkv[2] * kkv[2] + kkv[3] * kkv[3])));
    const f32x4 kkn = kkv * (1.0f / fmaxf(nrm, 1e-12f));
    const f32x4 k1 = k0 * (1.0f + (a - 1.0f) * C.kaw);
    const f32x4 rk = r1 * k1 * C.rkw;
    const float bc = red16((rk[0] + rk[1]) + (rk[2] + rk[3]));
    *(LAS f32x4*)(sb + 4 * cg) = R.dc; *(LAS f32x4*)(sb + 64 + 4 * cg) = -kkn; *(LAS f32x4*)(sb + 128 + 4 * cg) = kkn * a;
    *(LAS f32x4*)(sb + 192 + 4 * cg) = k1; *(LAS f32x4*)(sb + 256 + 4 * cg) = r1;
    if ((cg >> 2) == qr) *(LAS f32x4*)(sb + 320 + 4 * (cg & 3)) = v1;
    if (bonus_dst != nullptr && cg == 0) *bonus_dst = bc;
}
struct ScanVec { f32x4 w, a, b, k, r; float v; };
DI void scan_ld(ScanVec& V, const LAS float* sb, int cg, int vrow) {
    V.w = *(const LAS f32x4*)(sb + 4 * cg); V.a = *(const LAS f32x4*)(sb + 64 + 4 * cg); V.b = *(const LAS f32x4*)(sb + 128 + 4 * cg);
    V.k = *(const LAS f32x4*)(sb + 192 + 4 * cg); V.r = *(const LAS f32x4*)(sb + 256 + 4 * cg); V.v = sb[320 + vrow];
}
DI float scan_step(f32x4& st, const ScanVec& V) {
    const f32x4 t = st * V.w + V.k * V.v;
    const float sa = red16((st[0] * V.a[0] + st[1] * V.a[1]) + (st[2] * V.a[2] + st[3] * V.a[3]));
    st = t + V.b * sa;
    return red16((st[0] * V.r[0] + st[1] * V.r[1]) + (st[2] * V.r[2] + st[3] * V.r[3]));
}
#define SC_BAR() do { asm volatile("s_waitcnt lgkmcnt(0)" ::: "memory"); __builtin_amdgcn_s_barrier(); asm volatile("" ::: "memory"); } while (0)

DI void scan_phase(const float* const* in, unsigned char* ws, LAS unsigned char* lds, int wave, int lane) {
    float* y = (float*)(ws + WS_Y); float* bonus = (float*)(ws + WS_BONUS);
    constexpr int NCHUNK = SEQ / SC_STEPS;
    for (int task = blockIdx.x; task < BATCH * NHB * 4; task += gridDim.x) {
        const int bh = task >> 2, qr = task & 3, b = bh >> 5, h = bh & 31;
        const int rl = lane >> 4, cg = lane & 15;
        __syncthreads();
        if (wave < 4) {
            f32x4 st = {0.f, 0.f, 0.f, 0.f}; const int vrow = 4 * wave + rl;
            SC_BAR();
            for (int c = 0; c < NCHUNK; ++c) {
                const LAS unsigned char* buf = lds + (c & 1) * SC_BUF_BYTES; LAS float* yb = (LAS float*)(lds + SC_Y_OFF + (c & 1) * 2048);
                ScanVec A, B; scan_ld(A, (const LAS float*)buf, cg, vrow);
#pragma unroll 2
                for (int s = 0; s < SC_STEPS; s += 2) {
                    scan_ld(B, (const LAS float*)(buf + (s + 1) * SC_STEP_BYTES), cg, vrow);
                    const float y0 = scan_step(st, A);
                    if (s + 2 < SC_STEPS) scan_ld(A, (const LAS float*)(buf + (s + 2) * SC_STEP_BYTES), cg, vrow);
                    const float y1 = scan_step(st, B);
                    if (cg == 0) { yb[s * 16 + vrow] = y0; yb[(s + 1) * 16 + vrow] = y1; }
                }
                SC_BAR();
            }
        } else {
            const int lw = wave - 4, col0 = h * HDB + 4 * cg;
            ScanConst C; C.mu_r = *(const f32x4*)(in[I_MU_RKV] + col0); C.mu_k = *(const f32x4*)(in[I_MU_RKV] + DB + col0); C.mu_v = *(const f32x4*)(in[I_MU_RKV] + 2 * DB + col0);
            C.kkw = *(const f32x4*)(in[I_KK] + col0); C.kaw = *(const f32x4*)(in[I_KA] + col0); C.rkw = *(const f32x4*)(in[I_RK] + col0);
            ScanRaw R0, R1;
            const int s0 = 4 * lw + rl, s1 = 4 * (lw + 4) + rl;
            scan_issue(R0, ws, b, h, s0, cg); scan_issue(R1, ws, b, h, s1, cg);
            { LAS float* base = (LAS float*)(lds);
              scan_emit(R0, C, base + s0 * (SC_STEP_BYTES / 4), cg, qr, qr == 0 ? bonus + (size_t)(b * SEQ + s0) * NHB + h : nullptr);
              scan_emit(R1, C, base + s1 * (SC_STEP_BYTES / 4), cg, qr, qr == 0 ? bonus + (size_t)(b * SEQ + s1) * NHB + h : nullptr); }
            scan_issue(R0, ws, b, h, SC_STEPS + s0, cg); scan_issue(R1, ws, b, h, SC_STEPS + s1, cg);
            SC_BAR();
            for (int c = 0; c < NCHUNK; ++c) {
                if (c + 1 < NCHUNK) { LAS float* base = (LAS float*)(lds + ((c + 1) & 1) * SC_BUF_BYTES); const int t0 = (c + 1) * SC_STEPS;
                    scan_emit(R0, C, base + s0 * (SC_STEP_BYTES / 4), cg, qr, qr == 0 ? bonus + (size_t)(b * SEQ + t0 + s0) * NHB + h : nullptr);
                    scan_emit(R1, C, base + s1 * (SC_STEP_BYTES / 4), cg, qr, qr == 0 ? bonus + (size_t)(b * SEQ + t0 + s1) * NHB + h : nullptr); }
                if (c + 2 < NCHUNK) { const int t0 = (c + 2) * SC_STEPS; scan_issue(R0, ws, b, h, t0 + s0, cg); scan_issue(R1, ws, b, h, t0 + s1, cg); }
                if (c >= 1 && lw == 0) { const LAS float* yb = (const LAS float*)(lds + SC_Y_OFF + ((c - 1) & 1) * 2048);
                    const int s = lane >> 1, hf = lane & 1, t = (c - 1) * SC_STEPS + s; float* dst = y + (size_t)(b * SEQ + t) * DB + h * HDB + 16 * qr + 8 * hf;
                    *(f32x4*)dst = *(const LAS f32x4*)(yb + s * 16 + 8 * hf); *(f32x4*)(dst + 4) = *(const LAS f32x4*)(yb + s * 16 + 8 * hf + 4); }
                SC_BAR();
            }
            if (lw == 0) { const LAS float* yb = (const LAS float*)(lds + SC_Y_OFF + ((NCHUNK - 1) & 1) * 2048);
                const int s = lane >> 1, hf = lane & 1, t = (NCHUNK - 1) * SC_STEPS + s; float* dst = y + (size_t)(b * SEQ + t) * DB + h * HDB + 16 * qr + 8 * hf;
                *(f32x4*)dst = *(const LAS f32x4*)(yb + s * 16 + 8 * hf); *(f32x4*)(dst + 4) = *(const LAS f32x4*)(yb + s * 16 + 8 * hf + 4); }
        }
    }
}

DI void gn_phase(const float* const* in, unsigned char* ws, int gw, int NGW, int lane) {
    const float* y = (const float*)(ws + WS_Y); const bf16* vb = (const bf16*)(ws + WS_VB); const bf16* gout = (const bf16*)(ws + WS_GOUT);
    const float* bonus = (const float*)(ws + WS_BONUS); bf16* ro = (bf16*)(ws + WS_AO) + (size_t)M * DB;
    const int per = (M * 8 + NGW - 1) / NGW, it0 = gw * per, it1 = (it0 + per < M * 8) ? it0 + per : M * 8;
    const int hh = lane >> 4, cg = lane & 15;
#pragma unroll 2
    for (int it = it0; it < it1; ++it) {
        const int m = it >> 3, h = (it & 7) * 4 + hh, col = h * HDB + 4 * cg; const size_t o = (size_t)m * DB + col;
        const f32x4 yv = *(const f32x4*)(y + o);
        const f32x4 vc = bf4(*(const v2u*)(vb + o)), g4 = bf4(*(const v2u*)(gout + o));
        f32x4 vp = {0.f, 0.f, 0.f, 0.f}; if (m & (SEQ - 1)) vp = bf4(*(const v2u*)(vb + o - DB));
        const float bc = bonus[(size_t)m * NHB + h];
        const f32x4 lw = *(const f32x4*)(in[I_LNW] + col), lb = *(const f32x4*)(in[I_LNB] + col), muv = *(const f32x4*)(in[I_MU_RKV] + 2 * DB + col);
        const float mean = red16((yv[0] + yv[1]) + (yv[2] + yv[3])) * (1.0f / 64.0f); const f32x4 d = yv - mean;
        const float var = red16((d[0] * d[0] + d[1] * d[1]) + (d[2] * d[2] + d[3] * d[3])) * (1.0f / 64.0f);
        const f32x4 yn = d * (1.0f / sqrtf(var + GN_EPS)) * lw + lb;
        const f32x4 v1 = vc + (vp - vc) * muv;
        const f32x4 res = (yn + v1 * bc) * g4;
        v2u w; w.x = pk2(res[0], res[1]); w.y = pk2(res[2], res[3]);
        *(v2u*)(ro + o) = w;
    }
}

DI void final_phase(const float* const* in, unsigned char* ws, float* out, int gw, int NGW, int lane) {
    const float* ss3 = (const float*)(ws + SS3_OFF); const float* nf = in[I_NORM_FINAL];
    for (int m = gw; m < M; m += NGW) { const float r = 1.0f / sqrtf(ss3[m] * (1.0f / D) + RMS_EPS);
        GAS f32x4* o = (GAS f32x4*)(out + (size_t)m * D) + lane; const GAS f32x4* g = (const GAS f32x4*)nf + lane;
#pragma unroll 4
        for (int j = 0; j < 16; ++j) { f32x4 v = o[64 * j]; const f32x4 gg = g[64 * j]; v = v * r * gg; o[64 * j] = v; } }
}

#ifndef MK_N_LAUNCHES
#define MK_N_LAUNCHES 1
#endif
constexpr int N_PHASES = 13;
#ifndef REP_P2
#define REP_P2 1
#endif
#ifndef REP_P3
#define REP_P3 1
#endif
#ifndef REP_P6
#define REP_P6 1
#endif
#ifndef REP_P7
#define REP_P7 1
#endif
#ifndef REP_C
#define REP_C 1
#endif
#ifndef PG8_SP2
#define PG8_SP2 true
#endif
#ifndef PG8_ALIGN
#define PG8_ALIGN true
#endif

__global__ void __launch_bounds__(NWAVES * 64, 2) hybrid_fwd(Args args) {
    extern __shared__ __attribute__((aligned(16))) unsigned char lds_raw[];
    LAS unsigned char* lds = (LAS unsigned char*)lds_raw;
    volatile LAS unsigned* MISC = (volatile LAS unsigned*)(lds + MISC_OFF);
    const int wave = __builtin_amdgcn_readfirstlane(threadIdx.x >> 6);
    const int G = gridDim.x, gw = blockIdx.x * NWAVES + wave, NGW = G * NWAVES;
    unsigned char* ws = args.ws; const float* const* in = args.in;
    { const int tid0 = wave * 64 + lane_opaque(); for (int u = tid0; u < (LDS_BYTES - LDSCTL_OFF) / 4; u += NWAVES * 64) ((LAS unsigned*)(lds + LDSCTL_OFF))[u] = 0u; }
    __syncthreads();
    unsigned* ctl = (unsigned*)(ws + WS_CTL);
    XcdBarrier bar; bar.bar = ctl + CW_BAR; bar.x = 0; bar.st = nullptr;
    const bool multi = (args.ph_hi - args.ph_lo) > 1;
    if (multi) bar = xcd_barrier_post(ctl + CW_BAR, MISC + 8, wave == 0 && lane_opaque() == 0);
    const int lo = args.ph_lo, hi = args.ph_hi;
#ifndef PHASE_MASK
#define PHASE_MASK 0x3fff
#endif
#define IN(k) ((((PHASE_MASK) >> (k)) & 1) && lo <= (k) && (k) < hi)
#define SEAM(k) do { if (IN(k) && IN((k) + 1)) xcd_barrier(bar, wave == 0 && lane_opaque() == 0); } while (0)
#define LANE lane_opaque()
    LAS float* scr = (LAS float*)(lds + RING_OFF + wave * 16384);

    if (IN(0)) { const int lane = LANE; for (int rep = 0; rep < REP_C; ++rep) { convert_set_a(in, ws, scr, gw, NGW, lane); prologue_rows(in, ws, gw, NGW, lane); } }
    SEAM(0);
    if (IN(1)) {
        pg8::Gemm g{(const bf16*)(ws + WS_XB), (const bf16*)(ws + WS_WCAT), M, NCAT, D}; pg8::StaticOrder S; S.init(M, NCAT, G, (int)blockIdx.x);
        epi::InProj E{(bf16*)(ws + WS_Q), (bf16*)(ws + WS_K), (bf16*)(ws + WS_V), (bf16*)(ws + WS_QI), (bf16*)(ws + WS_KI), (bf16*)(ws + WS_RB), (bf16*)(ws + WS_KB), (bf16*)(ws + WS_VB),
                      (bf16*)(ws + WS_LORA), (bf16*)(ws + WS_GATES), (float*)(ws + WS_WI), (const float*)(ws + WS_RSTDX), (const float*)(ws + WS_RCOS), (const float*)(ws + WS_RSIN)};
        pg8::gemm_phase<epi::InProj, pg8::StaticOrder, PG8_ALIGN, PG8_SP2>(lds + RING_OFF, g, S, E, wave);
    }
    SEAM(1);
    if (IN(2)) { for (int rep = 0; rep < REP_P2; ++rep) indexer_phase(ws, lds + RING_OFF, wave); }
    SEAM(2);
    if (IN(3)) { for (int rep = 0; rep < REP_P3; ++rep) attn_phase(ws, lds + RING_OFF, wave, LANE); }
    SEAM(3);
    if (IN(4)) build_alora(ws, blockIdx.x * (NWAVES * 64) + wave * 64 + LANE, G * NWAVES * 64);
    SEAM(4);
    if (IN(5)) {
        int k256 = 256; asm volatile("" : "+s"(k256));
        pg8::Gemm g{(const bf16*)(ws + WS_ALORA), (const bf16*)(ws + WS_WL2), 3 * M, 3 * DB, k256}; epi::Stack3Order S{G, (int)blockIdx.x};
        epi::LoraUp E{(float*)(ws + WS_DECAY), (bf16*)(ws + WS_AOUT), (bf16*)(ws + WS_GOUT), in[I_W0], in[I_A0]};
        pg8::gemm_phase<epi::LoraUp, epi::Stack3Order, PG8_ALIGN, PG8_SP2>(lds + RING_OFF, g, S, E, wave);
    }
    SEAM(5);
    if (IN(6)) { for (int rep = 0; rep < REP_P6; ++rep) scan_phase(in, ws, lds + RING_OFF, wave, LANE); }
    SEAM(6);
    if (IN(7)) { for (int rep = 0; rep < REP_P7; ++rep) gn_phase(in, ws, gw, NGW, LANE); }
    if (IN(7)) { const int lane = LANE; __syncthreads(); for (int rep = 0; rep < REP_C; ++rep) convert_set_b(in, ws, scr, gw, NGW, lane); }
    SEAM(7);
    if (IN(8)) {
        pg8::Gemm g{(const bf16*)(ws + WS_AO), (const bf16*)(ws + WS_WPAB), 2 * M, 2 * D, DA}; epi::ChainOrder S; S.so.init(M, D, G, (int)blockIdx.x);
        epi::GateMix E{(const bf16*)(ws + WS_GATES), in[I_BGATE], (bf16*)(ws + WS_MIX)};
        pg8::gemm_phase<epi::GateMix, epi::ChainOrder, PG8_ALIGN, PG8_SP2>(lds + RING_OFF, g, S, E, wave);
    }
    SEAM(8);
    if (IN(9)) {
        pg8::Gemm g{(const bf16*)(ws + WS_MIX), (const bf16*)(ws + WS_WO), M, D, D}; pg8::StaticOrder S; S.init(M, D, G, (int)blockIdx.x);
        epi::Resid E{in[I_X], args.out, (bf16*)(ws + WS_H1B), (float*)(ws + SS1_OFF)};
        pg8::gemm_phase<epi::Resid, pg8::StaticOrder, PG8_ALIGN, PG8_SP2>(lds + RING_OFF, g, S, E, wave);
    }
    SEAM(9);
    if (IN(10)) {
        pg8::Gemm g{(const bf16*)(ws + WS_H1B), (const bf16*)(ws + WS_W13), M, N13, D}; pg8::StaticOrder S; S.init(M, N13, G, (int)blockIdx.x);
        epi::FfnUp E{(const float*)(ws + SS1_OFF), (bf16*)(ws + WS_U)};
        pg8::gemm_phase<epi::FfnUp, pg8::StaticOrder, PG8_ALIGN, PG8_SP2>(lds + RING_OFF, g, S, E, wave);
    }
    SEAM(10);
    if (IN(11)) {
        { pg8::Gemm g{(const bf16*)(ws + WS_U), (const bf16*)(ws + WS_W2), M, D, DFF}; pg8::StaticOrder S; S.init(M, D, G, (int)blockIdx.x);
          epi::Resid E{args.out, args.out, (bf16*)(ws + WS_H2B), (float*)(ws + SS2_OFF)};
          pg8::gemm_phase<epi::Resid, pg8::StaticOrder, PG8_ALIGN, PG8_SP2>(lds + RING_OFF, g, S, E, wave); }
        { int k256 = 256; asm volatile("" : "+s"(k256));
          pg8::Gemm g{(const bf16*)(ws + WS_PB), (const bf16*)(ws + WS_WPLE), M, D, k256}; pg8::StaticOrder S; S.init(M, D, G, (int)blockIdx.x);
          epi::StoreBf E{(bf16*)(ws + WS_PP), D};
          pg8::gemm_phase<epi::StoreBf, pg8::StaticOrder, PG8_ALIGN, PG8_SP2>(lds + RING_OFF, g, S, E, wave); }
    }
    SEAM(11);
    if (IN(12)) {
        pg8::Gemm g{(const bf16*)(ws + WS_H2B), (const bf16*)(ws + WS_WPG), M, D, D}; pg8::StaticOrder S; S.init(M, D, G, (int)blockIdx.x);
        epi::PleGate E{args.out, (const bf16*)(ws + WS_PP), (const float*)(ws + SS2_OFF), (float*)(ws + SS3_OFF)};
        pg8::gemm_phase<epi::PleGate, pg8::StaticOrder, PG8_ALIGN, PG8_SP2>(lds + RING_OFF, g, S, E, wave);
    }
    SEAM(12);
    if (IN(13)) final_phase(in, ws, args.out, gw, NGW, LANE);
#undef IN
#undef SEAM
#undef LANE
}

extern "C" void kernel_launch(void* const* d_in, const int* in_sizes, int n_in, void* d_out, int out_size, void* d_ws, size_t ws_size, hipStream_t stream) {
    static int grid = 0;
    if (grid == 0) {
        if (n_in != 32 || in_sizes[0] != M * D || out_size != M * D || ws_size < WS_END) { fprintf(stderr, "kernel_launch: unexpected shapes: n_in %d in0 %d out %d ws %zu (need %zu)\n", n_in, n_in > 0 ? in_sizes[0] : -1, out_size, ws_size, (size_t)WS_END); grid = -1; return; }
        int dev = 0, cus = 0, per_cu = 0;
        if (hipGetDevice(&dev) != hipSuccess || hipDeviceGetAttribute(&cus, hipDeviceAttributeMultiprocessorCount, dev) != hipSuccess) { grid = -1; return; }
        if (hipFuncSetAttribute((const void*)hybrid_fwd, hipFuncAttributeMaxDynamicSharedMemorySize, LDS_BYTES) != hipSuccess) { fprintf(stderr, "kernel_launch: hipFuncSetAttribute failed\n"); grid = -1; return; }
        if (hipOccupancyMaxActiveBlocksPerMultiprocessor(&per_cu, (const void*)hybrid_fwd, NWAVES * 64, LDS_BYTES) != hipSuccess || per_cu < 1) fprintf(stderr, "kernel_launch: occupancy query says %d\n", per_cu);
        (void)hipGetLastError();
        grid = cus;
    }
    if (grid < 0) return;
    if (hipMemsetAsync((char*)d_ws + WS_CTL, 0, CTL_ZERO_BYTES, stream) != hipSuccess) return;
    Args a{};
    for (int i = 0; i < 32; ++i) a.in[i] = (const float*)d_in[i];
    a.out = (float*)d_out; a.ws = (unsigned char*)d_ws;
#if MK_N_LAUNCHES == 1
    a.ph_lo = 0; a.ph_hi = N_PHASES + 1;
    hipLaunchKernelGGL(hybrid_fwd, dim3(grid), dim3(NWAVES * 64), LDS_BYTES, stream, a);
#else
    for (int p = 0; p <= N_PHASES; ++p) { a.ph_lo = p; a.ph_hi = p + 1; hipLaunchKernelGGL(hybrid_fwd, dim3(grid), dim3(NWAVES * 64), LDS_BYTES, stream, a); }
#endif
}
```

Measured before the change: 11.22 ms.

## Overlap RWKV scan with sparse attention and widen weight transpose tiles

Merges the separate attention phase into the RWKV scan phase, so sparse attention workers run concurrently with the scan tasks through LDS counters, and removes one grid-wide barrier. The scan is restructured around per-task producer and consumer waves and writes y to the output buffer as scratch. Weight conversion now transposes 64-column tiles through a swizzled packed-bf16 LDS layout with vectorized loads, which changes the LoRA column layout. It also hoists rstd loads in epilogues, batches prologue row loads, uses fmed3 for relu and pins indexer registers. These changes add a lot of complex inter-wave synchronization and layout coupling.

```diff
diff --git a/kernel.hip b/kernel.hip
--- a/kernel.hip
+++ b/kernel.hip
@@ -271,6 +271,11 @@
         { const int ln_ = lane_opaque(); fr = ln_ & 15; fq = ln_ >> 4; }
         const int pn = u.pn, row0 = u.pm * BM + wr * 64 + fr;
         int kind = 0, ld, cb; bf16* dst;
+        float rsv[2][4];
+#pragma unroll
+        for (int ai = 0; ai < 2; ++ai)
+#pragma unroll
+            for (int m = 0; m < 4; ++m) rsv[ai][m] = rstd[row0 + ai * HALF + m * 16];
         if (pn < 8)       { kind = 1; dst = q;  ld = DA;  cb = pn * 256; }
         else if (pn < 10) { kind = 1; dst = k;  ld = KVD; cb = (pn - 8) * 256; }
         else if (pn < 12) { dst = v;  ld = KVD; cb = (pn - 10) * 256; }
@@ -285,7 +290,7 @@
 #pragma unroll
             for (int ai = 0; ai < 2; ++ai)
 #pragma unroll
-                for (int m = 0; m < 4; ++m) { const int row = row0 + ai * HALF + m * 16; const float rs = rstd[row];
+                for (int m = 0; m < 4; ++m) { const int row = row0 + ai * HALF + m * 16; const float rs = rsv[ai][m];
 #pragma unroll
                     for (int bj = 0; bj < 2; ++bj) *(v4u*)(dst + (size_t)row * ld + cb + bj * HALF + wc * 32 + 8 * fq) = pack8(acc[ai][bj][m][0] * rs, acc[ai][bj][m][1] * rs); }
         } else if (kind == 1 || wc < 2) {
@@ -293,7 +298,7 @@
 #pragma unroll
             for (int ai = 0; ai < 2; ++ai)
 #pragma unroll
-                for (int m = 0; m < 4; ++m) { const int row = row0 + ai * HALF + m * 16; const float rs = rstd[row];
+                for (int m = 0; m < 4; ++m) { const int row = row0 + ai * HALF + m * 16; const float rs = rsv[ai][m];
                     const f4 c0 = *(const f4*)(rcos + (size_t)row * 64 + dd0), c1 = *(const f4*)(rcos + (size_t)row * 64 + dd0 + 4);
                     const f4 s0 = *(const f4*)(rsin + (size_t)row * 64 + dd0), s1 = *(const f4*)(rsin + (size_t)row * 64 + dd0 + 4);
                     const f4 a0 = acc[ai][0][m][0] * rs, a1 = acc[ai][0][m][1] * rs, b0 = acc[ai][1][m][0] * rs, b1 = acc[ai][1][m][1] * rs;
@@ -304,7 +309,7 @@
 #pragma unroll
             for (int ai = 0; ai < 2; ++ai)
 #pragma unroll
-                for (int m = 0; m < 4; ++m) { const int row = row0 + ai * HALF + m * 16; const float rs = rstd[row] * 0.25f;
+                for (int m = 0; m < 4; ++m) { const int row = row0 + ai * HALF + m * 16; const float rs = rsv[ai][m] * 0.25f;
                     *(f4*)(wi + (size_t)row * 16 + 8 * fq) = acc[ai][0][m][0] * rs; *(f4*)(wi + (size_t)row * 16 + 8 * fq + 4) = acc[ai][0][m][1] * rs; }
         }
     }
@@ -410,10 +415,15 @@
     DI void operator()(f4 (&acc)[2][2][4][2], const Unit& u, int wr, int wc, int fr, int fq) const {
         { const int ln_ = lane_opaque(); fr = ln_ & 15; fq = ln_ >> 4; }
         const int row0 = u.pm * BM + wr * 64 + fr, col0 = u.pn * HALF + wc * 32 + 8 * fq;
+        float rr[2][4];
 #pragma unroll
         for (int ai = 0; ai < 2; ++ai)
 #pragma unroll
-            for (int m = 0; m < 4; ++m) { const int row = row0 + ai * HALF + m * 16; const float r = __builtin_amdgcn_rsqf(ss[row] * (1.0f / D) + RMS_EPS);
+            for (int m = 0; m < 4; ++m) rr[ai][m] = ss[row0 + ai * HALF + m * 16];
+#pragma unroll
+        for (int ai = 0; ai < 2; ++ai)
+#pragma unroll
+            for (int m = 0; m < 4; ++m) { const int row = row0 + ai * HALF + m * 16; const float r = __builtin_amdgcn_rsqf(rr[ai][m] * (1.0f / D) + RMS_EPS);
                 f4 o0, o1;
 #pragma unroll
                 for (int e = 0; e < 4; ++e) { const float a0 = acc[ai][0][m][0][e] * r, a1 = acc[ai][0][m][1][e] * r;
@@ -496,7 +506,7 @@
 constexpr size_t WS_IDX = 382 * MiB;
 constexpr size_t WS_DECAY = 126 * MiB;
 constexpr size_t WS_AOUT = 254 * MiB;
-constexpr size_t WS_ALORA = 382 * MiB;
+constexpr size_t WS_ALORA = 318 * MiB;
 constexpr size_t WS_W13 = 126 * MiB;
 constexpr size_t WS_W2 = 298 * MiB;
 constexpr size_t WS_Q = 416 * MiB, WS_K = 480 * MiB, WS_V = 496 * MiB, WS_QI = 512 * MiB, WS_KI = 576 * MiB;
@@ -523,77 +533,84 @@
        I_WPA, I_WPB, I_WGATE, I_BGATE, I_WO, I_NORM_FFN, I_WFFN1, I_WFFN3, I_WFFN2, I_WPLEG, I_WPLE, I_NORM_FINAL };
 
 struct TrSrc { const float* p; int ld, col0, nvalid, kvalid; const float* ksc; const float* mu; int mumode; };
-DI void tr_item(const TrSrc& s, bf16* WT, int dK, int n0, int k0, LAS float* scr, int lane) {
-    const int nn = lane & 31;
-#pragma unroll 8
-    for (int i = 0; i < 32; ++i) { const int kk = 2 * i + (lane >> 5), k = k0 + kk; float v = 0.f;
-        if (nn < s.nvalid && k < s.kvalid) { v = s.p[(size_t)k * s.ld + s.col0 + nn]; if (s.ksc) v *= s.ksc[k];
-            if (s.mumode == 1) v *= (1.0f - s.mu[k]); else if (s.mumode == 2) v *= s.mu[k]; }
-        scr[kk * 33 + nn] = v; }
+DI void tr_item(const TrSrc& s, bf16* WT, int dK, int n0, int k0, LAS unsigned* T, int lane) {
+    const int ng = lane & 15, kq = lane >> 4;
+    f32x4 v[8][2]; f32x2 sc[8];
+    const bool nok = 4 * ng < s.nvalid;
+#pragma unroll
+    for (int st = 0; st < 8; ++st) { const int k = k0 + 8 * st + 2 * kq;
+#pragma unroll
+        for (int j = 0; j < 2; ++j) v[st][j] = (nok && k + j < s.kvalid) ? *(const f32x4*)(s.p + (size_t)(k + j) * s.ld + s.col0 + 4 * ng) : (f32x4){0.f, 0.f, 0.f, 0.f};
+        f32x2 c = {1.f, 1.f};
+        if (s.ksc) c = *(const f32x2*)(s.ksc + k);
+        if (s.mumode == 1) { const f32x2 m = *(const f32x2*)(s.mu + k); c = c * (1.0f - m); } else if (s.mumode == 2) { const f32x2 m = *(const f32x2*)(s.mu + k); c = c * m; }
+        sc[st] = c; }
+#pragma unroll
+    for (int st = 0; st < 8; ++st) { const int kp = 4 * st + kq;
+#pragma unroll
+        for (int i = 0; i < 4; ++i) T[(4 * ng + i) * 32 + (kp ^ (4 * (ng & 7)))] = pk2(v[st][0][i] * sc[st][0], v[st][1][i] * sc[st][1]); }
     LDS_WAIT(); asm volatile("" ::: "memory");
-    const int c = lane & 7;
-#pragma unroll
-    for (int j = 0; j < 4; ++j) { const int n = (lane >> 3) + 8 * j; const LAS float* t = scr + (8 * c) * 33 + n;
-        v4u o; o.x = pk2(t[0 * 33], t[1 * 33]); o.y = pk2(t[2 * 33], t[3 * 33]); o.z = pk2(t[4 * 33], t[5 * 33]); o.w = pk2(t[6 * 33], t[7 * 33]);
-        *(GAS v4u*)(WT + (size_t)(n0 + n) * dK + k0 + 8 * c) = o; }
+#pragma unroll
+    for (int j = 0; j < 8; ++j) { const int n = (lane >> 3) + 8 * j, c = lane & 7;
+        *(GAS v4u*)(WT + (size_t)(n0 + n) * dK + k0 + 8 * c) = *(const LAS v4u*)(T + n * 32 + 4 * (c ^ ((n >> 2) & 7))); }
     LDS_WAIT(); asm volatile("" ::: "memory");
 }
 DI TrSrc src_wcat(const float* const* in, int n0) {
-    TrSrc s; s.p = in[I_W_IN]; s.ld = DIN; s.col0 = 0; s.nvalid = 32; s.kvalid = D; s.ksc = in[I_NORM_MIX]; s.mu = nullptr; s.mumode = 0;
-    const int tile = n0 >> 8, p = n0 & 255, bj = p >> 7, x = p & 127;
-    if (tile < 8)        s.col0 = 0    + (2 * tile + (x >> 6)) * 128 + 64 * bj + (x & 63);
-    else if (tile < 10)  s.col0 = 2048 + (2 * (tile - 8) + (x >> 6)) * 128 + 64 * bj + (x & 63);
+    TrSrc s; s.p = in[I_W_IN]; s.ld = DIN; s.col0 = 0; s.nvalid = 64; s.kvalid = D; s.ksc = in[I_NORM_MIX]; s.mu = nullptr; s.mumode = 0;
+    const int tile = n0 >> 8, p = n0 & 255, bj = p >> 7, hh = (p >> 6) & 1;
+    if (tile < 8)        s.col0 = 0    + (2 * tile + hh) * 128 + 64 * bj;
+    else if (tile < 10)  s.col0 = 2048 + (2 * (tile - 8) + hh) * 128 + 64 * bj;
     else if (tile < 12)  s.col0 = 2560 + (tile - 10) * 256 + p;
-    else if (tile < 20)  s.col0 = 3072 + (2 * (tile - 12) + (x >> 6)) * 128 + 64 * bj + (x & 63);
-    else if (tile == 20) { if (x < 64) s.col0 = 5120 + 64 * bj + x; else if (bj == 0 && x == 64) { s.col0 = 5248; s.nvalid = 16; } else s.nvalid = 0; }
+    else if (tile < 20)  s.col0 = 3072 + (2 * (tile - 12) + hh) * 128 + 64 * bj;
+    else if (tile == 20) { if (hh == 0) s.col0 = 5120 + 64 * bj; else if (bj == 0) { s.col0 = 5248; s.nvalid = 16; } else s.nvalid = 0; }
     else if (tile < 45)  s.col0 = 5264 + (tile - 21) * 256 + p;
     else if (tile < 49)  { const int c = (tile - 45) * 256 + p;
-        if (c < 96)       { s.p = in[I_W1]; s.ld = 96;  s.col0 = c;       s.mu = in[I_MU_WAG];         s.mumode = 1; }
-        else if (c < 192) { s.p = in[I_A1]; s.ld = 96;  s.col0 = c - 96;  s.mu = in[I_MU_WAG] + D;     s.mumode = 1; }
-        else if (c < 448) { s.p = in[I_G1]; s.ld = 256; s.col0 = c - 192; s.mu = in[I_MU_WAG] + 2 * D; s.mumode = 1; }
-        else if (c < 544) { s.p = in[I_W1]; s.ld = 96;  s.col0 = c - 448; s.mu = in[I_MU_WAG];         s.mumode = 2; }
-        else if (c < 640) { s.p = in[I_A1]; s.ld = 96;  s.col0 = c - 544; s.mu = in[I_MU_WAG] + D;     s.mumode = 2; }
-        else if (c < 896) { s.p = in[I_G1]; s.ld = 256; s.col0 = c - 640; s.mu = in[I_MU_WAG] + 2 * D; s.mumode = 2; }
-        else s.nvalid = 0; }
+        const int seg = c < 128 ? 0 : c < 256 ? 1 : c < 512 ? 2 : c < 640 ? 3 : c < 768 ? 4 : 5, sbeg = seg == 0 ? 0 : seg == 1 ? 128 : seg == 2 ? 256 : seg == 3 ? 512 : seg == 4 ? 640 : 768;
+        const int kind = seg % 3;
+        s.p = in[kind == 0 ? I_W1 : (kind == 1 ? I_A1 : I_G1)]; s.ld = kind == 2 ? 256 : 96; s.col0 = c - sbeg; s.mu = in[I_MU_WAG] + kind * D; s.mumode = seg < 3 ? 1 : 2;
+        if (kind != 2) s.nvalid = (s.col0 == 0) ? 64 : 32; }
     else { s.p = in[I_WGATE]; s.ld = 2 * D; s.col0 = (tile - 49) * 256 + p; }
     return s;
 }
-DI TrSrc src_plain(const float* p, int ld, int col0, int kvalid, const float* ksc) { TrSrc s; s.p = p; s.ld = ld; s.col0 = col0; s.nvalid = 32; s.kvalid = kvalid; s.ksc = ksc; s.mu = nullptr; s.mumode = 0; return s; }
-
-DI void convert_set_a(const float* const* in, unsigned char* ws, LAS float* scr, int gw, int NGW, int lane) {
-    constexpr int I0 = (NCAT / 32) * (D / 64);
-    constexpr int I1 = (D / 32) * (DA / 64);
-    constexpr int I3 = (D / 32) * (D / 64);
-    constexpr int I5 = (D / 32) * (DPLE / 64);
-    constexpr int I6 = (DB / 32) * (256 / 64);
+DI TrSrc src_plain(const float* p, int ld, int col0, int kvalid, const float* ksc) { TrSrc s; s.p = p; s.ld = ld; s.col0 = col0; s.nvalid = 64; s.kvalid = kvalid; s.ksc = ksc; s.mu = nullptr; s.mumode = 0; return s; }
+
+DI void convert_set_a(const float* const* in, unsigned char* ws, LAS unsigned* scr, int gw, int NGW, int lane) {
+    constexpr int I0 = (NCAT / 64) * (D / 64);
+    constexpr int I1 = (D / 64) * (DA / 64);
+    constexpr int I3 = (D / 64) * (D / 64);
+    constexpr int I5 = (D / 64) * (DPLE / 64);
+    constexpr int I6 = (DB / 64) * (256 / 64);
     constexpr int NITEMS = I0 + 2 * I1 + 2 * I3 + I5 + 3 * I6;
     for (int it = gw; it < NITEMS; it += NGW) {
         int r = it;
-        if (r < I0) { const int nblk = NCAT / 32, kb = r / nblk, nb = r % nblk; tr_item(src_wcat(in, 32 * nb), (bf16*)(ws + WS_WCAT), D, 32 * nb, 64 * kb, scr, lane); continue; } r -= I0;
-        if (r < 2 * I1) { const int w = r / I1; r -= w * I1; const int nblk = D / 32, kb = r / nblk, nb = r % nblk;
-            tr_item(src_plain(in[w ? I_WPB : I_WPA], D, 32 * nb, DA, nullptr), (bf16*)(ws + WS_WPAB) + (size_t)w * D * DA, DA, 32 * nb, 64 * kb, scr, lane); continue; } r -= 2 * I1;
-        if (r < 2 * I3) { const int w = r / I3; r -= w * I3; const int nblk = D / 32, kb = r / nblk, nb = r % nblk;
-            tr_item(src_plain(in[w ? I_WPLEG : I_WO], D, 32 * nb, D, nullptr), (bf16*)(ws + (w ? WS_WPG : WS_WO)), D, 32 * nb, 64 * kb, scr, lane); continue; } r -= 2 * I3;
-        if (r < I5) { const int nblk = D / 32, kb = r / nblk, nb = r % nblk; tr_item(src_plain(in[I_WPLE], D, 32 * nb, DPLE, nullptr), (bf16*)(ws + WS_WPLE), DPLE, 32 * nb, 64 * kb, scr, lane); continue; } r -= I5;
-        { const int w = r / I6; r -= w * I6; const int nblk = DB / 32, kb = r / nblk, nb = r % nblk;
-          tr_item(src_plain(in[w == 0 ? I_W2 : (w == 1 ? I_A2 : I_G2)], DB, 32 * nb, w == 2 ? 256 : 96, nullptr), (bf16*)(ws + WS_WL2) + (size_t)w * DB * 256, 256, 32 * nb, 64 * kb, scr, lane); }
-    }
-}
-DI void convert_set_b(const float* const* in, unsigned char* ws, LAS float* scr, int gw, int NGW, int lane) {
-    constexpr int I0 = (N13 / 32) * (D / 64), I1 = (D / 32) * (DFF / 64);
+        if (r < I0) { const int nblk = NCAT / 64, kb = r / nblk, nb = r % nblk; tr_item(src_wcat(in, 64 * nb), (bf16*)(ws + WS_WCAT), D, 64 * nb, 64 * kb, scr, lane); continue; } r -= I0;
+        if (r < 2 * I1) { const int w = r / I1; r -= w * I1; const int nblk = D / 64, kb = r / nblk, nb = r % nblk;
+            tr_item(src_plain(in[w ? I_WPB : I_WPA], D, 64 * nb, DA, nullptr), (bf16*)(ws + WS_WPAB) + (size_t)w * D * DA, DA, 64 * nb, 64 * kb, scr, lane); continue; } r -= 2 * I1;
+        if (r < 2 * I3) { const int w = r / I3; r -= w * I3; const int nblk = D / 64, kb = r / nblk, nb = r % nblk;
+            tr_item(src_plain(in[w ? I_WPLEG : I_WO], D, 64 * nb, D, nullptr), (bf16*)(ws + (w ? WS_WPG : WS_WO)), D, 64 * nb, 64 * kb, scr, lane); continue; } r -= 2 * I3;
+        if (r < I5) { const int nblk = D / 64, kb = r / nblk, nb = r % nblk; tr_item(src_plain(in[I_WPLE], D, 64 * nb, DPLE, nullptr), (bf16*)(ws + WS_WPLE), DPLE, 64 * nb, 64 * kb, scr, lane); continue; } r -= I5;
+        { const int w = r / I6; r -= w * I6; const int nblk = DB / 64, kb = r / nblk, nb = r % nblk;
+          tr_item(src_plain(in[w == 0 ? I_W2 : (w == 1 ? I_A2 : I_G2)], DB, 64 * nb, w == 2 ? 256 : 96, nullptr), (bf16*)(ws + WS_WL2) + (size_t)w * DB * 256, 256, 64 * nb, 64 * kb, scr, lane); }
+    }
+}
+DI void convert_set_b(const float* const* in, unsigned char* ws, LAS unsigned* scr, int gw, int NGW, int lane) {
+    constexpr int I0 = (N13 / 64) * (D / 64), I1 = (D / 64) * (DFF / 64);
     for (int it = gw; it < I0 + I1; it += NGW) {
         int r = it;
-        if (r < I0) { const int nblk = N13 / 32, kb = r / nblk, nb = r % nblk, n0 = 32 * nb, tile = n0 >> 8, p = n0 & 255;
+        if (r < I0) { const int nblk = N13 / 64, kb = r / nblk, nb = r % nblk, n0 = 64 * nb, tile = n0 >> 8, p = n0 & 255;
             tr_item(src_plain(in[(p >> 7) ? I_WFFN3 : I_WFFN1], DFF, tile * 128 + (p & 127), D, in[I_NORM_FFN]), (bf16*)(ws + WS_W13), D, n0, 64 * kb, scr, lane); continue; } r -= I0;
-        { const int nblk = D / 32, kb = r / nblk, nb = r % nblk; tr_item(src_plain(in[I_WFFN2], D, 32 * nb, DFF, nullptr), (bf16*)(ws + WS_W2), DFF, 32 * nb, 64 * kb, scr, lane); }
+        { const int nblk = D / 64, kb = r / nblk, nb = r % nblk; tr_item(src_plain(in[I_WFFN2], D, 64 * nb, DFF, nullptr), (bf16*)(ws + WS_W2), DFF, 64 * nb, 64 * kb, scr, lane); }
     }
 }
 DI void prologue_rows(const float* const* in, unsigned char* ws, int gw, int NGW, int lane) {
     const float* x = in[I_X]; bf16* xb = (bf16*)(ws + WS_XB); float* rstd = (float*)(ws + WS_RSTDX);
     for (int m = gw; m < M; m += NGW) {
         const GAS f32x4* xr = (const GAS f32x4*)(x + (size_t)m * D) + lane; GAS v2u* o = (GAS v2u*)(xb + (size_t)m * D) + lane; float s = 0.f;
-#pragma unroll 4
-        for (int j = 0; j < 16; ++j) { const f32x4 v = xr[64 * j]; s += (v.x * v.x + v.y * v.y) + (v.z * v.z + v.w * v.w); v2u w; w.x = pk2(v.x, v.y); w.y = pk2(v.z, v.w); o[64 * j] = w; }
+f32x4 xv[16];
+#pragma unroll
+        for (int j = 0; j < 16; ++j) xv[j] = xr[64 * j];
+#pragma unroll
+        for (int j = 0; j < 16; ++j) { const f32x4 v = xv[j]; s += (v.x * v.x + v.y * v.y) + (v.z * v.z + v.w * v.w); v2u w; w.x = pk2(v.x, v.y); w.y = pk2(v.z, v.w); o[64 * j] = w; }
         s = wave_sum(s);
         if (lane == 0) rstd[m] = 1.0f / sqrtf(s * (1.0f / D) + RMS_EPS);
     }
@@ -618,7 +635,7 @@
     for (int e = gtid; e < 3 * M * 32; e += NT) {
         const int which = e / (M * 32), r = e - which * (M * 32), m = r >> 5, j0 = (r & 31) * 8;
         f32x4 o0 = {0.f, 0.f, 0.f, 0.f}, o1 = o0;
-        const int width = which == 2 ? 256 : 96, ca = which == 0 ? 0 : (which == 1 ? 96 : 192), cbb = which == 0 ? 448 : (which == 1 ? 544 : 640);
+        const int width = which == 2 ? 256 : 96, ca = which == 0 ? 0 : (which == 1 ? 128 : 256), cbb = which == 0 ? 512 : (which == 1 ? 640 : 768);
         if (j0 < width) {
             f32x4 c0, c1, p0 = {0.f, 0.f, 0.f, 0.f}, p1 = p0;
             epi::unpack8(*(const v4u*)(L + (size_t)m * LORA_LD + ca + j0), c0, c1);
@@ -664,6 +681,12 @@
     __syncthreads();
     { LAS v4u* d = (LAS v4u*)(lds + lkey * IDX_TS + lpart * 32); d[0] = st0; d[1] = st1; }
     __syncthreads();
+#pragma unroll
+    for (int rt = 0; rt < 2; ++rt) {
+#pragma unroll
+        for (int ks = 0; ks < 8; ++ks) asm volatile("; pin %0" : "+v"(af[rt][ks]));
+#pragma unroll
+        for (int j = 0; j < 4; ++j) asm volatile("; pin %0" : "+v"(wg[rt][j])); }
     for (int kt = 0; kt < nk; ++kt) {
         if (kt + 1 < nk) { const v4u* g = (const v4u*)(kbase + (size_t)((kt + 1) * 64 + lkey) * HDI + lpart * 16); st0 = g[0]; st1 = g[1]; }
         const LAS unsigned char* tb = lds + (kt & 1) * IDX_TILE_BYTES;
@@ -681,18 +704,18 @@
                 for (int ks = 0; ks < 8; ++ks) c = __builtin_amdgcn_mfma_f32_32x32x16_bf16(af[rt][ks], bfr[ks], c, 0, 0, 0);
                 float s = 0.f;
 #pragma unroll
-                for (int j = 0; j < 16; ++j) s += wg[rt][j >> 2][j & 3] * fmaxf(c[j], 0.f);
+                for (int j = 0; j < 16; ++j) s += wg[rt][j >> 2][j & 3] * __builtin_amdgcn_fmed3f(c[j], 0.f, 3.0e38f);
                 scratch[(size_t)(4 * wave + 2 * rt + kh) * SEQ + kt * 64 + 32 * ct + r] = s;
             }
         }
         if (kt + 1 < nk) { LAS v4u* d = (LAS v4u*)(lds + ((kt + 1) & 1) * IDX_TILE_BYTES + lkey * IDX_TS + lpart * 32); d[0] = st0; d[1] = st1; }
-        __syncthreads();
+        asm volatile("s_waitcnt lgkmcnt(0)" ::: "memory"); __builtin_amdgcn_s_barrier(); asm volatile("" ::: "memory");
     }
 }
 
 DI void select_unit(unsigned char* ws, LAS unsigned char* lds, int b, int blk, const float* scratch, int wave) {
     int* idx = (int*)(ws + WS_IDX);
-    LAS unsigned* hist = (LAS unsigned*)(lds + IDX_HIST_OFF + wave * 1024);
+    LAS unsigned* hist = (LAS unsigned*)(lds + IDX_HIST_OFF + wave * 8192);
     for (int qq = 0; qq < 4; ++qq) {
         const int lane = lane_opaque(); const unsigned long long lt_mask = (1ull << lane) - 1ull;
         const int ql = wave * 4 + qq, t = blk * 32 + ql, n = t + 1;
@@ -707,13 +730,18 @@
         unsigned prefix = 0u, pmask = 0u; int kk = TOPK;
         for (int pass = 0; pass < 4; ++pass) {
             const int shift = 24 - 8 * pass;
-            hist[lane] = 0u; hist[lane + 64] = 0u; hist[lane + 128] = 0u; hist[lane + 192] = 0u;
+#pragma unroll
+            for (int z = 0; z < 8; ++z) *(LAS v4u*)(hist + 4 * (lane + 64 * z)) = (v4u){0u, 0u, 0u, 0u};
+            LAS unsigned* hc = hist + 256 * (lane & 7);
 #pragma unroll
             for (int j = 0; j < 32; ++j) if (64 * j < n4) {
 #pragma unroll
-                for (int c = 0; c < 4; ++c) { const unsigned u = key[j][c]; if ((u & pmask) == prefix) __hip_atomic_fetch_add(hist + ((u >> shift) & 255u), 1u, __ATOMIC_RELAXED, __HIP_MEMORY_SCOPE_WORKGROUP); } }
+                for (int c = 0; c < 4; ++c) { const unsigned u = key[j][c]; if ((u & pmask) == prefix) __hip_atomic_fetch_add(hc + ((u >> shift) & 255u), 1u, __ATOMIC_RELAXED, __HIP_MEMORY_SCOPE_WORKGROUP); } }
             LDS_WAIT(); asm volatile("" ::: "memory");
-            const int c0 = (int)hist[4 * lane], c1 = (int)hist[4 * lane + 1], c2 = (int)hist[4 * lane + 2], c3 = (int)hist[4 * lane + 3];
+            v4u hs = {0u, 0u, 0u, 0u};
+#pragma unroll
+            for (int z = 0; z < 8; ++z) hs += *(const LAS v4u*)(hist + 256 * z + 4 * lane);
+            const int c0 = (int)hs.x, c1 = (int)hs.y, c2 = (int)hs.z, c3 = (int)hs.w;
             const int T = c0 + c1 + c2 + c3; int S = T;
 #pragma unroll
             for (int o = 1; o < 64; o <<= 1) { const int v = __shfl_down(S, o); if (lane + o < 64) S += v; }
@@ -754,23 +782,29 @@
         for (int half = 0; half < 2; ++half) { const int blk = half ? 255 - j : j;
             indexer_unit(ws, lds, b, blk, scratch, wave);
             VM_WAIT(); __syncthreads();
-            select_unit(ws, lds, b, blk, scratch, wave);
+#ifndef REP_SEL
+#define REP_SEL 1
+#endif
+            for (int rs_ = 0; rs_ < REP_SEL; ++rs_) select_unit(ws, lds, b, blk, scratch, wave);
             VM_WAIT(); __syncthreads(); }
     }
 }
 
 typedef int v4i __attribute__((ext_vector_type(4)));
-DI void attn_phase(unsigned char* ws, LAS unsigned char* lds, int wave, int lane) {
+DI void attn_worker(unsigned char* ws, LAS unsigned char* lds, LAS unsigned* qctr, int wave, int lane) {
     const bf16* q = (const bf16*)(ws + WS_Q); const bf16* kbuf = (const bf16*)(ws + WS_K); const bf16* vbuf = (const bf16*)(ws + WS_V);
     const int* idx = (const int*)(ws + WS_IDX); bf16* ao = (bf16*)(ws + WS_AO);
     LAS int* idl = (LAS int*)(lds + wave * 5120); LAS float* pl = (LAS float*)(lds + wave * 5120 + 1024);
     const int G = gridDim.x, bg = blockIdx.x & 7, b = bg >> 2, g = bg & 3;
-    const int nw = ((G - bg + 7) >> 3) * NWAVES, wv = (blockIdx.x >> 3) * NWAVES + wave;
+    const int nbk = (G - bg + 7) >> 3, rank = blockIdx.x >> 3, nq = (SEQ - rank + nbk - 1) / nbk;
     const int kr = lane & 15, kq = lane >> 4;
     const int kg = lane >> 4, dg = lane & 15;
     const bf16* kbase = kbuf + (size_t)(b * SEQ) * KVD + g * 128 + 8 * kq;
     const bf16* vbase = vbuf + (size_t)(b * SEQ) * KVD + g * 128 + 8 * dg;
-    for (int t = wv; t < SEQ; t += nw) {
+    for (;;) {
+        unsigned qi_ = 0u; if (lane == 0) qi_ = __hip_atomic_fetch_add(qctr, 1u, __ATOMIC_RELAXED, __HIP_MEMORY_SCOPE_WORKGROUP);
+        const int qn = __builtin_amdgcn_readfirstlane((int)qi_); if (qn >= nq) break;
+        const int t = rank + nbk * qn;
         const int mq = b * SEQ + t, nvalid = (t + 1 < TOPK) ? t + 1 : TOPK;
 #pragma unroll
         for (int c = 0; c < 4; ++c) idl[lane + 64 * c] = idx[(size_t)mq * TOPK + lane + 64 * c];
@@ -884,73 +918,89 @@
     if ((cg >> 2) == qr) *(LAS f32x4*)(sb + 320 + 4 * (cg & 3)) = v1;
     if (bonus_dst != nullptr && cg == 0) *bonus_dst = bc;
 }
-struct ScanVec { f32x4 w, a, b, k, r; float v; };
+DI float red8(float x) { x = dpp_add<0xB1>(x); x = dpp_add<0x4E>(x); x = dpp_add<0x141>(x); return x; }
+struct ScanVec { f32x4 w0, w1, a0, a1, b0, b1, k0, k1, r0, r1; float v; };
 DI void scan_ld(ScanVec& V, const LAS float* sb, int cg, int vrow) {
-    V.w = *(const LAS f32x4*)(sb + 4 * cg); V.a = *(const LAS f32x4*)(sb + 64 + 4 * cg); V.b = *(const LAS f32x4*)(sb + 128 + 4 * cg);
-    V.k = *(const LAS f32x4*)(sb + 192 + 4 * cg); V.r = *(const LAS f32x4*)(sb + 256 + 4 * cg); V.v = sb[320 + vrow];
-}
-DI float scan_step(f32x4& st, const ScanVec& V) {
-    const f32x4 t = st * V.w + V.k * V.v;
-    const float sa = red16((st[0] * V.a[0] + st[1] * V.a[1]) + (st[2] * V.a[2] + st[3] * V.a[3]));
-    st = t + V.b * sa;
-    return red16((st[0] * V.r[0] + st[1] * V.r[1]) + (st[2] * V.r[2] + st[3] * V.r[3]));
-}
-#define SC_BAR() do { asm volatile("s_waitcnt lgkmcnt(0)" ::: "memory"); __builtin_amdgcn_s_barrier(); asm volatile("" ::: "memory"); } while (0)
-
-DI void scan_phase(const float* const* in, unsigned char* ws, LAS unsigned char* lds, int wave, int lane) {
-    float* y = (float*)(ws + WS_Y); float* bonus = (float*)(ws + WS_BONUS);
+    V.w0 = *(const LAS f32x4*)(sb + 8 * cg); V.w1 = *(const LAS f32x4*)(sb + 8 * cg + 4); V.a0 = *(const LAS f32x4*)(sb + 64 + 8 * cg); V.a1 = *(const LAS f32x4*)(sb + 64 + 8 * cg + 4);
+    V.b0 = *(const LAS f32x4*)(sb + 128 + 8 * cg); V.b1 = *(const LAS f32x4*)(sb + 128 + 8 * cg + 4); V.k0 = *(const LAS f32x4*)(sb + 192 + 8 * cg); V.k1 = *(const LAS f32x4*)(sb + 192 + 8 * cg + 4);
+    V.r0 = *(const LAS f32x4*)(sb + 256 + 8 * cg); V.r1 = *(const LAS f32x4*)(sb + 256 + 8 * cg + 4); V.v = sb[320 + vrow];
+}
+DI float scan_step(f32x4& s0, f32x4& s1, const ScanVec& V) {
+    const f32x4 t0 = s0 * V.w0 + V.k0 * V.v, t1 = s1 * V.w1 + V.k1 * V.v;
+    const f32x4 p = s0 * V.a0 + s1 * V.a1;
+    const float sa = red8((p[0] + p[1]) + (p[2] + p[3]));
+    s0 = t0 + V.b0 * sa; s1 = t1 + V.b1 * sa;
+    const f32x4 q = s0 * V.r0 + s1 * V.r1;
+    return red8((q[0] + q[1]) + (q[2] + q[3]));
+}
+DI void lds_signal(LAS unsigned* p, int lane) { asm volatile("s_waitcnt lgkmcnt(0)" ::: "memory"); if (lane == 0) __hip_atomic_fetch_add(p, 1u, __ATOMIC_RELAXED, __HIP_MEMORY_SCOPE_WORKGROUP); }
+DI void lds_wait_ge(LAS unsigned* p, unsigned v) {
+    unsigned spins = 0;
+    while ((unsigned)__builtin_amdgcn_readfirstlane(__hip_atomic_load(p, __ATOMIC_RELAXED, __HIP_MEMORY_SCOPE_WORKGROUP)) < v) { __builtin_amdgcn_s_sleep(1); if (++spins > (1u << 24)) break; }
+    asm volatile("" ::: "memory");
+}
+constexpr int SC_YW_OFF = 2 * SC_BUF_BYTES;
+constexpr int SC_NSCAN = 2, SC_NLOAD = 2;
+
+DI void scan_task(const float* const* in, unsigned char* ws, float* y, LAS unsigned char* lds, LAS unsigned* ctr, int task, int wave, int lane) {
+    float* bonus = (float*)(ws + WS_BONUS);
     constexpr int NCHUNK = SEQ / SC_STEPS;
-    for (int task = blockIdx.x; task < BATCH * NHB * 4; task += gridDim.x) {
-        const int bh = task >> 2, qr = task & 3, b = bh >> 5, h = bh & 31;
-        const int rl = lane >> 4, cg = lane & 15;
+    const int bh = task >> 2, qr = task & 3, b = bh >> 5, h = bh & 31;
+    if (wave < SC_NSCAN) {
+        const int rl = lane >> 3, cg = lane & 7, vrow = 8 * wave + rl;
+        f32x4 s0 = {0.f, 0.f, 0.f, 0.f}, s1 = s0;
+        LAS float* yb = (LAS float*)(lds + SC_YW_OFF + wave * 1024);
+        for (int c = 0; c < NCHUNK; ++c) {
+            lds_wait_ge(ctr, (unsigned)(c + 1)); lds_wait_ge(ctr + 1, (unsigned)(c + 1));
+            const LAS unsigned char* buf = lds + (c & 1) * SC_BUF_BYTES;
+            ScanVec A, B; scan_ld(A, (const LAS float*)buf, cg, vrow);
+#pragma unroll 2
+            for (int s = 0; s < SC_STEPS; s += 2) {
+                scan_ld(B, (const LAS float*)(buf + (s + 1) * SC_STEP_BYTES), cg, vrow);
+                const float y0 = scan_step(s0, s1, A);
+                if (s + 2 < SC_STEPS) scan_ld(A, (const LAS float*)(buf + (s + 2) * SC_STEP_BYTES), cg, vrow);
+                const float y1 = scan_step(s0, s1, B);
+                if (cg == 0) { yb[s * 8 + rl] = y0; yb[(s + 1) * 8 + rl] = y1; }
+            }
+            lds_signal(ctr + 2 + wave, lane);
+            { const int s = lane >> 1, hf = lane & 1, t = c * SC_STEPS + s;
+              *(f32x4*)(y + (size_t)(b * SEQ + t) * DB + h * HDB + 16 * qr + 8 * wave + 4 * hf) = *(const LAS f32x4*)(yb + s * 8 + 4 * hf); }
+            asm volatile("s_waitcnt lgkmcnt(0)" ::: "memory");
+        }
+    } else if (wave < SC_NSCAN + SC_NLOAD) {
+        const int lw = wave - SC_NSCAN, rl = lane >> 4, cg = lane & 15, col0 = h * HDB + 4 * cg;
+        ScanConst C; C.mu_r = *(const f32x4*)(in[I_MU_RKV] + col0); C.mu_k = *(const f32x4*)(in[I_MU_RKV] + DB + col0); C.mu_v = *(const f32x4*)(in[I_MU_RKV] + 2 * DB + col0);
+        C.kkw = *(const f32x4*)(in[I_KK] + col0); C.kaw = *(const f32x4*)(in[I_KA] + col0); C.rkw = *(const f32x4*)(in[I_RK] + col0);
+        ScanRaw R[4];
+#pragma unroll
+        for (int p = 0; p < 4; ++p) scan_issue(R[p], ws, b, h, 4 * (lw + 2 * p) + rl, cg);
+        for (int c = 0; c < NCHUNK; ++c) {
+            if (c >= 2) { lds_wait_ge(ctr + 2, (unsigned)(c - 1)); lds_wait_ge(ctr + 3, (unsigned)(c - 1)); }
+            LAS float* base = (LAS float*)(lds + (c & 1) * SC_BUF_BYTES); const int t0 = c * SC_STEPS;
+#pragma unroll
+            for (int p = 0; p < 4; ++p) { const int st = 4 * (lw + 2 * p) + rl;
+                scan_emit(R[p], C, base + st * (SC_STEP_BYTES / 4), cg, qr, qr == 0 ? bonus + (size_t)(b * SEQ + t0 + st) * NHB + h : nullptr);
+                if (c + 1 < NCHUNK) scan_issue(R[p], ws, b, h, t0 + SC_STEPS + st, cg); }
+            lds_signal(ctr + lw, lane);
+        }
+    }
+}
+
+constexpr int ATT_LDS_OFF = 90112;
+DI void scan_attn_phase(const float* const* in, unsigned char* ws, float* y, LAS unsigned char* lds, LAS unsigned* ctr, int wave, int lane) {
+    bool first = true;
+    for (int task = blockIdx.x; task < BATCH * NHB * 4 || first; task += gridDim.x) {
         __syncthreads();
-        if (wave < 4) {
-            f32x4 st = {0.f, 0.f, 0.f, 0.f}; const int vrow = 4 * wave + rl;
-            SC_BAR();
-            for (int c = 0; c < NCHUNK; ++c) {
-                const LAS unsigned char* buf = lds + (c & 1) * SC_BUF_BYTES; LAS float* yb = (LAS float*)(lds + SC_Y_OFF + (c & 1) * 2048);
-                ScanVec A, B; scan_ld(A, (const LAS float*)buf, cg, vrow);
-#pragma unroll 2
-                for (int s = 0; s < SC_STEPS; s += 2) {
-                    scan_ld(B, (const LAS float*)(buf + (s + 1) * SC_STEP_BYTES), cg, vrow);
-                    const float y0 = scan_step(st, A);
-                    if (s + 2 < SC_STEPS) scan_ld(A, (const LAS float*)(buf + (s + 2) * SC_STEP_BYTES), cg, vrow);
-                    const float y1 = scan_step(st, B);
-                    if (cg == 0) { yb[s * 16 + vrow] = y0; yb[(s + 1) * 16 + vrow] = y1; }
-                }
-                SC_BAR();
-            }
-        } else {
-            const int lw = wave - 4, col0 = h * HDB + 4 * cg;
-            ScanConst C; C.mu_r = *(const f32x4*)(in[I_MU_RKV] + col0); C.mu_k = *(const f32x4*)(in[I_MU_RKV] + DB + col0); C.mu_v = *(const f32x4*)(in[I_MU_RKV] + 2 * DB + col0);
-            C.kkw = *(const f32x4*)(in[I_KK] + col0); C.kaw = *(const f32x4*)(in[I_KA] + col0); C.rkw = *(const f32x4*)(in[I_RK] + col0);
-            ScanRaw R0, R1;
-            const int s0 = 4 * lw + rl, s1 = 4 * (lw + 4) + rl;
-            scan_issue(R0, ws, b, h, s0, cg); scan_issue(R1, ws, b, h, s1, cg);
-            { LAS float* base = (LAS float*)(lds);
-              scan_emit(R0, C, base + s0 * (SC_STEP_BYTES / 4), cg, qr, qr == 0 ? bonus + (size_t)(b * SEQ + s0) * NHB + h : nullptr);
-              scan_emit(R1, C, base + s1 * (SC_STEP_BYTES / 4), cg, qr, qr == 0 ? bonus + (size_t)(b * SEQ + s1) * NHB + h : nullptr); }
-            scan_issue(R0, ws, b, h, SC_STEPS + s0, cg); scan_issue(R1, ws, b, h, SC_STEPS + s1, cg);
-            SC_BAR();
-            for (int c = 0; c < NCHUNK; ++c) {
-                if (c + 1 < NCHUNK) { LAS float* base = (LAS float*)(lds + ((c + 1) & 1) * SC_BUF_BYTES); const int t0 = (c + 1) * SC_STEPS;
-                    scan_emit(R0, C, base + s0 * (SC_STEP_BYTES / 4), cg, qr, qr == 0 ? bonus + (size_t)(b * SEQ + t0 + s0) * NHB + h : nullptr);
-                    scan_emit(R1, C, base + s1 * (SC_STEP_BYTES / 4), cg, qr, qr == 0 ? bonus + (size_t)(b * SEQ + t0 + s1) * NHB + h : nullptr); }
-                if (c + 2 < NCHUNK) { const int t0 = (c + 2) * SC_STEPS; scan_issue(R0, ws, b, h, t0 + s0, cg); scan_issue(R1, ws, b, h, t0 + s1, cg); }
-                if (c >= 1 && lw == 0) { const LAS float* yb = (const LAS float*)(lds + SC_Y_OFF + ((c - 1) & 1) * 2048);
-                    const int s = lane >> 1, hf = lane & 1, t = (c - 1) * SC_STEPS + s; float* dst = y + (size_t)(b * SEQ + t) * DB + h * HDB + 16 * qr + 8 * hf;
-                    *(f32x4*)dst = *(const LAS f32x4*)(yb + s * 16 + 8 * hf); *(f32x4*)(dst + 4) = *(const LAS f32x4*)(yb + s * 16 + 8 * hf + 4); }
-                SC_BAR();
-            }
-            if (lw == 0) { const LAS float* yb = (const LAS float*)(lds + SC_Y_OFF + ((NCHUNK - 1) & 1) * 2048);
-                const int s = lane >> 1, hf = lane & 1, t = (NCHUNK - 1) * SC_STEPS + s; float* dst = y + (size_t)(b * SEQ + t) * DB + h * HDB + 16 * qr + 8 * hf;
-                *(f32x4*)dst = *(const LAS f32x4*)(yb + s * 16 + 8 * hf); *(f32x4*)(dst + 4) = *(const LAS f32x4*)(yb + s * 16 + 8 * hf + 4); }
-        }
-    }
-}
-
-DI void gn_phase(const float* const* in, unsigned char* ws, int gw, int NGW, int lane) {
-    const float* y = (const float*)(ws + WS_Y); const bf16* vb = (const bf16*)(ws + WS_VB); const bf16* gout = (const bf16*)(ws + WS_GOUT);
+        if (wave == 0 && lane < 8) ctr[lane] = 0u;
+        __syncthreads();
+        if (task < BATCH * NHB * 4) scan_task(in, ws, y, lds, ctr, task, wave, lane);
+        if (first) attn_worker(ws, lds + ATT_LDS_OFF, ctr + 4, wave, lane);
+        first = false;
+    }
+}
+
+DI void gn_phase(const float* const* in, unsigned char* ws, const float* y, int gw, int NGW, int lane) {
+    const bf16* vb = (const bf16*)(ws + WS_VB); const bf16* gout = (const bf16*)(ws + WS_GOUT);
     const float* bonus = (const float*)(ws + WS_BONUS); bf16* ro = (bf16*)(ws + WS_AO) + (size_t)M * DB;
     const int per = (M * 8 + NGW - 1) / NGW, it0 = gw * per, it1 = (it0 + per < M * 8) ? it0 + per : M * 8;
     const int hh = lane >> 4, cg = lane & 15;
@@ -996,6 +1046,9 @@
 #ifndef REP_P7
 #define REP_P7 1
 #endif
+#ifndef REP_P10
+#define REP_P10 1
+#endif
 #ifndef REP_C
 #define REP_C 1
 #endif
@@ -1026,7 +1079,7 @@
 #define IN(k) ((((PHASE_MASK) >> (k)) & 1) && lo <= (k) && (k) < hi)
 #define SEAM(k) do { if (IN(k) && IN((k) + 1)) xcd_barrier(bar, wave == 0 && lane_opaque() == 0); } while (0)
 #define LANE lane_opaque()
-    LAS float* scr = (LAS float*)(lds + RING_OFF + wave * 16384);
+    LAS unsigned* scr = (LAS unsigned*)(lds + RING_OFF + wave * 16384);
 
     if (IN(0)) { const int lane = LANE; for (int rep = 0; rep < REP_C; ++rep) { convert_set_a(in, ws, scr, gw, NGW, lane); prologue_rows(in, ws, gw, NGW, lane); } }
     SEAM(0);
@@ -1039,8 +1092,6 @@
     SEAM(1);
     if (IN(2)) { for (int rep = 0; rep < REP_P2; ++rep) indexer_phase(ws, lds + RING_OFF, wave); }
     SEAM(2);
-    if (IN(3)) { for (int rep = 0; rep < REP_P3; ++rep) attn_phase(ws, lds + RING_OFF, wave, LANE); }
-    SEAM(3);
     if (IN(4)) build_alora(ws, blockIdx.x * (NWAVES * 64) + wave * 64 + LANE, G * NWAVES * 64);
     SEAM(4);
     if (IN(5)) {
@@ -1050,9 +1101,9 @@
         pg8::gemm_phase<epi::LoraUp, epi::Stack3Order, PG8_ALIGN, PG8_SP2>(lds + RING_OFF, g, S, E, wave);
     }
     SEAM(5);
-    if (IN(6)) { for (int rep = 0; rep < REP_P6; ++rep) scan_phase(in, ws, lds + RING_OFF, wave, LANE); }
+    if (IN(6)) { for (int rep = 0; rep < REP_P6; ++rep) scan_attn_phase(in, ws, args.out, lds + RING_OFF, (LAS unsigned*)(lds + MISC_OFF + 64), wave, LANE); }
     SEAM(6);
-    if (IN(7)) { for (int rep = 0; rep < REP_P7; ++rep) gn_phase(in, ws, gw, NGW, LANE); }
+    if (IN(7)) { for (int rep = 0; rep < REP_P7; ++rep) gn_phase(in, ws, args.out, gw, NGW, LANE); }
     if (IN(7)) { const int lane = LANE; __syncthreads(); for (int rep = 0; rep < REP_C; ++rep) convert_set_b(in, ws, scr, gw, NGW, lane); }
     SEAM(7);
     if (IN(8)) {
@@ -1071,6 +1122,9 @@
         pg8::Gemm g{(const bf16*)(ws + WS_H1B), (const bf16*)(ws + WS_W13), M, N13, D}; pg8::StaticOrder S; S.init(M, N13, G, (int)blockIdx.x);
         epi::FfnUp E{(const float*)(ws + SS1_OFF), (bf16*)(ws + WS_U)};
         pg8::gemm_phase<epi::FfnUp, pg8::StaticOrder, PG8_ALIGN, PG8_SP2>(lds + RING_OFF, g, S, E, wave);
+#if REP_P10 > 1
+        pg8::gemm_phase<epi::FfnUp, pg8::StaticOrder, PG8_ALIGN, PG8_SP2>(lds + RING_OFF, g, S, E, wave);
+#endif
     }
     SEAM(10);
     if (IN(11)) {
```

Measured after the change: 10.13 ms. -9.7%, faster.
